# Kernel tuning notes

Hardware: AMD Instinct MI355X
Metric: run time of the kernel (lower is better)

Reference implementation:

```python
"""One inference step of a 4-layer hybrid streaming encoder trunk (chunk-causal, CHUNK=64).

Each layer (pre-RMSNorm residual sub-layers):
  1. parallel head groups: one combined input projection of rmsnorm(x), columns split into
     A) gated DeltaNet (4 heads, dk=dv=128, causal width-4 conv on q/k/v, per-head decay,
        per-token delta rule evaluated chunk by chunk, gated output RMSNorm),
     B) sliding-window GQA (4 q heads / 2 kv heads, hd=64, NoPE, QK-norm, learned sinks),
        query chunk c reads key chunks c-2..c (window 128 = 2 whole chunks + own chunk),
     C) short gated convolution y = Bg * conv3(Cg * h), 256 channels;
     the three group outputs (512 + 256 + 256) are concatenated into one output projection.
  2. cross-attention (4 heads, hd=256, QK-norm) into 256 memory tokens.
  3. ConvFFN: up-projection -> causal depthwise conv (width 3) -> SiLU gate -> down-projection.

Inputs: x_prompt (BATCH, SEQ, D), x_sample (DEC_BATCH, DEC_SEQ, D), mem_prompt (BATCH, 256, D),
  state_gdn (DEPTH, DEC_BATCH, 4, 128, 128), state_gdn_conv (DEPTH, DEC_BATCH, 3, 1536),
  cache_swa_k / cache_swa_v (DEPTH, DEC_BATCH, min(128, PAST_LEN), 2, 64),
  state_sc_conv (DEPTH, DEC_BATCH, 2, 256), cache_mem_k / cache_mem_v (DEPTH, DEC_BATCH, 256, 4, 256),
  state_ffn_conv (DEPTH, DEC_BATCH, 2, 2*D_FF), then the per-layer weights (leading DEPTH axis).

Returns (y_prompt (BATCH, SEQ, D), y_sample (DEC_BATCH, DEC_SEQ, D),
  p_state_gdn (DEPTH, BATCH, 4, 128, 128), p_state_gdn_conv (DEPTH, BATCH, 3, 1536),
  p_cache_swa_k, p_cache_swa_v (DEPTH, BATCH, min(128, SEQ), 2, 64),
  p_state_sc_conv (DEPTH, BATCH, 2, 256),
  p_cache_mem_k, p_cache_mem_v (DEPTH, BATCH, 256, 4, 256),
  p_state_ffn_conv (DEPTH, BATCH, 2, 2*D_FF),
  s_state_gdn (DEPTH, DEC_BATCH, 4, 128, 128), s_state_gdn_conv (DEPTH, DEC_BATCH, 3, 1536),
  s_swa_k_new, s_swa_v_new (DEPTH, DEC_BATCH, DEC_SEQ, 2, 64) [new rows for the window buffer],
  s_state_sc_conv (DEPTH, DEC_BATCH, 2, 256), s_state_ffn_conv (DEPTH, DEC_BATCH, 2, 2*D_FF)).
"""
import jax, jax.numpy as jnp
from jax import lax
import numpy as np

D_MODEL = 1024
BATCH = 2
SEQ = 8192
DEPTH = 4
DEC_BATCH = 16
DEC_SEQ = 16
PAST_LEN = 1024

CHUNK = 64
EPS = 1e-6
NEG_INF = -1e30
GDN_HEADS = 4
GDN_DK = 128
GDN_DV = 128
GDN_CONV = 4
GDN_QK = GDN_HEADS * GDN_DK
GDN_V = GDN_HEADS * GDN_DV
GDN_CONV_CH = 2 * GDN_QK + GDN_V
SWA_HEADS = 4
SWA_KV_HEADS = 2
SWA_GROUP = SWA_HEADS // SWA_KV_HEADS
SWA_HD = 64
WINDOW = 128
WIN_CHUNKS = WINDOW // CHUNK
SWA_Q = SWA_HEADS * SWA_HD
SWA_KV = SWA_KV_HEADS * SWA_HD
SC_WIDTH = 256
SC_CONV = 3
MEM_TOKENS = 256
MEM_HEADS = 4
MEM_HD = D_MODEL // MEM_HEADS
D_FF = 2816
FFN_CONV = 3
IN_SIZES = (GDN_CONV_CH, GDN_V, GDN_HEADS, GDN_HEADS, SWA_Q, SWA_KV, SWA_KV, SC_WIDTH, SC_WIDTH, SC_WIDTH)
D_IN = GDN_CONV_CH + GDN_V + 2 * GDN_HEADS + SWA_Q + 2 * SWA_KV + 3 * SC_WIDTH
MIX_WIDTH = GDN_V + SWA_Q + SC_WIDTH


def rmsnorm(x, g):
    xf = x.astype(jnp.float32)
    y = xf * lax.rsqrt(jnp.mean(xf * xf, axis=-1, keepdims=True) + EPS)
    return (y * g.astype(jnp.float32)).astype(x.dtype)


def l2norm(x):
    xf = x.astype(jnp.float32)
    return (xf * lax.rsqrt(jnp.sum(xf * xf, axis=-1, keepdims=True) + EPS)).astype(x.dtype)


def split_cols(a, sizes):
    out, o = [], 0
    for s in sizes:
        out.append(a[..., o:o + s])
        o += s
    return out


def causal_dwconv(x, buf, w):
    """x (B,T,C), buf (B,W-1,C) previous inputs (zeros = left padding), w (W,C).
    Returns y (B,T,C) and the last W-1 input rows."""
    W = w.shape[0]
    T = x.shape[1]
    xp = jnp.concatenate([buf.astype(x.dtype), x], axis=1)
    y = xp[:, 0:T] * w[0]
    for i in range(1, W):
        y = y + xp[:, i:i + T] * w[i]
    return y, xp[:, T:]


def gated_delta(q, k, v, g, beta, S0):
    """Per-token gated delta rule S_t = a_t (I - b_t k_t k_t^T) S_{t-1} + b_t k_t v_t^T, o_t = S_t^T q_t,
    evaluated chunk by chunk (WY form, exact). q,k (B,T,H,dk), v (B,T,H,dv), g (B,T,H) log-decay,
    beta (B,T,H), S0 (B,H,dk,dv). Returns o (B,T,H,dv) f32, S (B,H,dk,dv) f32."""
    B, T, H, dk = q.shape
    dv = v.shape[-1]
    C = CHUNK if T % CHUNK == 0 else T
    N = T // C

    def blk(a):
        a = a.reshape((B, N, C, H) + a.shape[3:])
        return jnp.moveaxis(a, (1, 3), (0, 2))

    qf, kf, vf = (blk(a).astype(jnp.float32) for a in (q, k, v))
    gc = jnp.cumsum(blk(g).astype(jnp.float32), axis=-1)
    bt = blk(beta).astype(jnp.float32)
    idx = jnp.arange(C)
    strict = idx[:, None] > idx[None, :]
    incl = idx[:, None] >= idx[None, :]
    diff = gc[..., :, None] - gc[..., None, :]
    dec_strict = jnp.exp(jnp.where(strict, diff, NEG_INF))
    dec_incl = jnp.exp(jnp.where(incl, diff, NEG_INF))
    kk = jnp.einsum('nbhid,nbhjd->nbhij', kf, kf)
    lower = bt[..., :, None] * kk * dec_strict + jnp.eye(C, dtype=jnp.float32)
    rhs = jnp.concatenate([bt[..., None] * vf, (bt * jnp.exp(gc))[..., None] * kf], axis=-1)
    sol = lax.linalg.triangular_solve(lower, rhs, left_side=True, lower=True, unit_diagonal=True)
    u0, wk = sol[..., :dv], sol[..., dv:]
    qk = jnp.einsum('nbhid,nbhjd->nbhij', qf, kf) * dec_incl
    qg = qf * jnp.exp(gc)[..., None]
    kd = kf * jnp.exp(gc[..., -1:] - gc)[..., None]
    gl = jnp.exp(gc[..., -1])

    def step(S, xs):
        u0c, wc, qkc, qgc, kdc, glc = xs
        u = u0c - jnp.einsum('bhck,bhkv->bhcv', wc, S)
        o = jnp.einsum('bhck,bhkv->bhcv', qgc, S) + jnp.einsum('bhij,bhjv->bhiv', qkc, u)
        S = glc[..., None, None] * S + jnp.einsum('bhck,bhcv->bhkv', kdc, u)
        return S, o

    S, o = lax.scan(step, S0.astype(jnp.float32), (u0, wk, qk, qg, kd, gl))
    o = jnp.moveaxis(o, (0, 2), (1, 3)).reshape(B, T, H, dv)
    return o, S


def sink_probs(s, sinks):
    """s (..., Hkv, G, Q, K) f32; sinks (SWA_HEADS,). Softmax with one extra learned sink logit per head."""
    sk = sinks.astype(jnp.float32).reshape(SWA_KV_HEADS, SWA_GROUP)[:, :, None, None]
    m = jnp.maximum(jnp.max(s, axis=-1, keepdims=True), sk)
    p = jnp.exp(s - m)
    return p / (jnp.sum(p, axis=-1, keepdims=True) + jnp.exp(sk - m))


def swa_prompt(q, k, v, sinks):
    """Banded chunk attention: query chunk c reads key chunks c-WIN_CHUNKS..c. q (B,T,Hq,hd), k/v (B,T,Hkv,hd)."""
    B, T = q.shape[:2]
    N = T // CHUNK
    qb = q.reshape(B, N, CHUNK, SWA_KV_HEADS, SWA_GROUP, SWA_HD)

    def band(a):
        ab = a.reshape(B, N, CHUNK, SWA_KV_HEADS, SWA_HD)
        ap = jnp.pad(ab, ((0, 0), (WIN_CHUNKS, 0), (0, 0), (0, 0), (0, 0)))
        return jnp.concatenate([ap[:, i:i + N] for i in range(WIN_CHUNKS + 1)], axis=2)

    kb, vb = band(k), band(v)
    key_chunk = jnp.arange(N)[:, None] + jnp.arange(WIN_CHUNKS + 1)[None, :] - WIN_CHUNKS
    valid = jnp.repeat(key_chunk >= 0, CHUNK, axis=1)
    s = jnp.einsum('bnqhgd,bnkhd->bnhgqk', qb, kb, preferred_element_type=jnp.float32) * (SWA_HD ** -0.5)
    s = jnp.where(valid[None, :, None, None, None, :], s, NEG_INF)
    p = sink_probs(s, sinks).astype(v.dtype)
    o = jnp.einsum('bnhgqk,bnkhd->bnqhgd', p, vb)
    return o.reshape(B, T, SWA_Q)


def swa_sample(q, k, v, k_past, v_past, sinks):
    """New frames form the start of a new chunk: they read the window buffer and each other."""
    B, T = q.shape[:2]
    qg = q.reshape(B, T, SWA_KV_HEADS, SWA_GROUP, SWA_HD)
    kk = jnp.concatenate([k_past.astype(k.dtype), k], axis=1)
    vv = jnp.concatenate([v_past.astype(v.dtype), v], axis=1)
    s = jnp.einsum('bqhgd,bkhd->bhgqk', qg, kk, preferred_element_type=jnp.float32) * (SWA_HD ** -0.5)
    p = sink_probs(s, sinks).astype(v.dtype)
    o = jnp.einsum('bhgqk,bkhd->bqhgd', p, vv)
    return o.reshape(B, T, SWA_Q)


def memory_kv(mem, lw):
    B, M, _ = mem.shape
    m = rmsnorm(mem, lw['mem_in_norm_g'])
    k = rmsnorm((m @ lw['w_mk']).reshape(B, M, MEM_HEADS, MEM_HD), lw['mem_k_norm_g'])
    v = (m @ lw['w_mv']).reshape(B, M, MEM_HEADS, MEM_HD)
    return k, v


def memory_attend(hn, mem_k, mem_v, lw):
    B, T, _ = hn.shape
    q = rmsnorm((hn @ lw['w_mq']).reshape(B, T, MEM_HEADS, MEM_HD), lw['mem_q_norm_g'])
    s = jnp.einsum('bqhd,bkhd->bhqk', q, mem_k.astype(q.dtype), preferred_element_type=jnp.float32) * (MEM_HD ** -0.5)
    p = jax.nn.softmax(s, axis=-1).astype(hn.dtype)
    o = jnp.einsum('bhqk,bkhd->bqhd', p, mem_v.astype(hn.dtype)).reshape(B, T, D_MODEL)
    return o @ lw['w_mo']


def trunk_layer(x, mem_k, mem_v, gdn_S0, gdn_buf, sc_buf, ffn_buf, swa_k_past, swa_v_past, lw):
    B, T, _ = x.shape
    xn = rmsnorm(x, lw['norm_mix_g'])
    (qkv_raw, z, a, b, sq, sk, sv, sc_b, sc_c, sc_h) = split_cols(xn @ lw['w_in'], IN_SIZES)
    qkv, gdn_buf_new = causal_dwconv(qkv_raw, gdn_buf, lw['w_gdn_conv'])
    qkv = jax.nn.silu(qkv)
    gq, gk, gv = split_cols(qkv, (GDN_QK, GDN_QK, GDN_V))
    gq = l2norm(gq.reshape(B, T, GDN_HEADS, GDN_DK)) * (GDN_DK ** -0.5)
    gk = l2norm(gk.reshape(B, T, GDN_HEADS, GDN_DK))
    gv = gv.reshape(B, T, GDN_HEADS, GDN_DV)
    log_decay = -jnp.exp(lw['gdn_a_log'].astype(jnp.float32)) * jax.nn.softplus(
        a.astype(jnp.float32) + lw['gdn_dt_bias'].astype(jnp.float32))
    beta = jax.nn.sigmoid(b.astype(jnp.float32))
    go, S = gated_delta(gq, gk, gv, log_decay, beta, gdn_S0)
    go = rmsnorm(go, lw['gdn_norm_g']) * jax.nn.silu(z.astype(jnp.float32).reshape(B, T, GDN_HEADS, GDN_DV))
    out_a = go.reshape(B, T, GDN_V).astype(x.dtype)
    sq = rmsnorm(sq.reshape(B, T, SWA_HEADS, SWA_HD), lw['swa_q_norm_g'])
    sk = rmsnorm(sk.reshape(B, T, SWA_KV_HEADS, SWA_HD), lw['swa_k_norm_g'])
    sv = sv.reshape(B, T, SWA_KV_HEADS, SWA_HD)
    if swa_k_past is None:
        out_b = swa_prompt(sq, sk, sv, lw['swa_sinks'])
    else:
        out_b = swa_sample(sq, sk, sv, swa_k_past, swa_v_past, lw['swa_sinks'])
    cu, sc_buf_new = causal_dwconv(sc_c * sc_h, sc_buf, lw['w_sc_conv'])
    out_c = sc_b * cu
    h = x + jnp.concatenate([out_a, out_b, out_c], axis=-1) @ lw['w_o']
    h = h + memory_attend(rmsnorm(h, lw['norm_mem_g']), mem_k, mem_v, lw)
    u, ffn_buf_new = causal_dwconv(rmsnorm(h, lw['norm_ffn_g']) @ lw['w_up'], ffn_buf, lw['w_ffn_conv'])
    ug, uv = split_cols(u, (D_FF, D_FF))
    h = h + (jax.nn.silu(ug) * uv) @ lw['w_down']
    return h, S.astype(x.dtype), gdn_buf_new, sc_buf_new, ffn_buf_new, sk, sv


def setup_inputs(seed: int = 0) -> dict:
    key = jax.random.key(seed)
    ks = iter(jax.random.split(key, 48))

    def nrm(shape, scale=1.0):
        return jax.random.normal(next(ks), shape, jnp.float32) * scale

    def dense(shape):
        return nrm(shape, shape[-2] ** -0.5)

    def gain(shape):
        return 1.0 + nrm(shape, 0.02)

    swa_buf = min(WINDOW, PAST_LEN)
    dt = jnp.exp(jax.random.uniform(next(ks), (DEPTH, GDN_HEADS), jnp.float32, np.log(1e-3), np.log(1e-1)))
    inputs = {
        'x_prompt': nrm((BATCH, SEQ, D_MODEL)),
        'x_sample': nrm((DEC_BATCH, DEC_SEQ, D_MODEL)),
        'mem_prompt': nrm((BATCH, MEM_TOKENS, D_MODEL)),
        'state_gdn': nrm((DEPTH, DEC_BATCH, GDN_HEADS, GDN_DK, GDN_DV), 0.1),
        'state_gdn_conv': nrm((DEPTH, DEC_BATCH, GDN_CONV - 1, GDN_CONV_CH)),
        'cache_swa_k': nrm((DEPTH, DEC_BATCH, swa_buf, SWA_KV_HEADS, SWA_HD)),
        'cache_swa_v': nrm((DEPTH, DEC_BATCH, swa_buf, SWA_KV_HEADS, SWA_HD)),
        'state_sc_conv': nrm((DEPTH, DEC_BATCH, SC_CONV - 1, SC_WIDTH)),
        'cache_mem_k': nrm((DEPTH, DEC_BATCH, MEM_TOKENS, MEM_HEADS, MEM_HD)),
        'cache_mem_v': nrm((DEPTH, DEC_BATCH, MEM_TOKENS, MEM_HEADS, MEM_HD)),
        'state_ffn_conv': nrm((DEPTH, DEC_BATCH, FFN_CONV - 1, 2 * D_FF)),
        'norm_mix_g': gain((DEPTH, D_MODEL)),
        'w_in': dense((DEPTH, D_MODEL, D_IN)),
        'w_gdn_conv': nrm((DEPTH, GDN_CONV, GDN_CONV_CH), GDN_CONV ** -0.5),
        'gdn_a_log': jnp.log(jax.random.uniform(next(ks), (DEPTH, GDN_HEADS), jnp.float32, 1.0, 16.0)),
        'gdn_dt_bias': dt + jnp.log(-jnp.expm1(-dt)),
        'gdn_norm_g': gain((DEPTH, GDN_DV)),
        'swa_q_norm_g': gain((DEPTH, SWA_HD)),
        'swa_k_norm_g': gain((DEPTH, SWA_HD)),
        'swa_sinks': nrm((DEPTH, SWA_HEADS), 0.5),
        'w_sc_conv': nrm((DEPTH, SC_CONV, SC_WIDTH), SC_CONV ** -0.5),
        'w_o': dense((DEPTH, MIX_WIDTH, D_MODEL)),
        'norm_mem_g': gain((DEPTH, D_MODEL)),
        'mem_in_norm_g': gain((DEPTH, D_MODEL)),
        'w_mq': dense((DEPTH, D_MODEL, D_MODEL)),
        'w_mk': dense((DEPTH, D_MODEL, D_MODEL)),
        'w_mv': dense((DEPTH, D_MODEL, D_MODEL)),
        'mem_q_norm_g': gain((DEPTH, MEM_HD)),
        'mem_k_norm_g': gain((DEPTH, MEM_HD)),
        'w_mo': dense((DEPTH, D_MODEL, D_MODEL)),
        'norm_ffn_g': gain((DEPTH, D_MODEL)),
        'w_up': dense((DEPTH, D_MODEL, 2 * D_FF)),
        'w_ffn_conv': nrm((DEPTH, FFN_CONV, 2 * D_FF), FFN_CONV ** -0.5),
        'w_down': dense((DEPTH, D_FF, D_MODEL)),
    }
    return inputs


def reference(x_prompt, x_sample, mem_prompt,
              state_gdn, state_gdn_conv, cache_swa_k, cache_swa_v, state_sc_conv,
              cache_mem_k, cache_mem_v, state_ffn_conv,
              norm_mix_g, w_in, w_gdn_conv, gdn_a_log, gdn_dt_bias, gdn_norm_g,
              swa_q_norm_g, swa_k_norm_g, swa_sinks, w_sc_conv, w_o,
              norm_mem_g, mem_in_norm_g, w_mq, w_mk, w_mv, mem_q_norm_g, mem_k_norm_g, w_mo,
              norm_ffn_g, w_up, w_ffn_conv, w_down):
    hp, hs = x_prompt, x_sample
    Bp, Tp, _ = x_prompt.shape
    keep = min(WINDOW, Tp)
    p_S, p_gb, p_sk, p_sv, p_sb, p_mk, p_mv, p_fb = [], [], [], [], [], [], [], []
    s_S, s_gb, s_sk, s_sv, s_sb, s_fb = [], [], [], [], [], []
    for l in range(DEPTH):
        lw = {
            'norm_mix_g': norm_mix_g[l], 'w_in': w_in[l], 'w_gdn_conv': w_gdn_conv[l],
            'gdn_a_log': gdn_a_log[l], 'gdn_dt_bias': gdn_dt_bias[l], 'gdn_norm_g': gdn_norm_g[l],
            'swa_q_norm_g': swa_q_norm_g[l], 'swa_k_norm_g': swa_k_norm_g[l], 'swa_sinks': swa_sinks[l],
            'w_sc_conv': w_sc_conv[l], 'w_o': w_o[l], 'norm_mem_g': norm_mem_g[l],
            'mem_in_norm_g': mem_in_norm_g[l], 'w_mq': w_mq[l], 'w_mk': w_mk[l], 'w_mv': w_mv[l],
            'mem_q_norm_g': mem_q_norm_g[l], 'mem_k_norm_g': mem_k_norm_g[l], 'w_mo': w_mo[l],
            'norm_ffn_g': norm_ffn_g[l], 'w_up': w_up[l], 'w_ffn_conv': w_ffn_conv[l], 'w_down': w_down[l],
        }
        mk, mv = memory_kv(mem_prompt, lw)
        dt_p = hp.dtype
        hp, S, gb, sb, fb, sk, sv = trunk_layer(
            hp, mk, mv,
            jnp.zeros((Bp, GDN_HEADS, GDN_DK, GDN_DV), dt_p),
            jnp.zeros((Bp, GDN_CONV - 1, GDN_CONV_CH), dt_p),
            jnp.zeros((Bp, SC_CONV - 1, SC_WIDTH), dt_p),
            jnp.zeros((Bp, FFN_CONV - 1, 2 * D_FF), dt_p),
            None, None, lw)
        p_S.append(S); p_gb.append(gb); p_sb.append(sb); p_fb.append(fb)
        p_sk.append(sk[:, Tp - keep:]); p_sv.append(sv[:, Tp - keep:])
        p_mk.append(mk); p_mv.append(mv)
        hs, S, gb, sb, fb, sk, sv = trunk_layer(
            hs, cache_mem_k[l], cache_mem_v[l], state_gdn[l], state_gdn_conv[l],
            state_sc_conv[l], state_ffn_conv[l], cache_swa_k[l], cache_swa_v[l], lw)
        s_S.append(S); s_gb.append(gb); s_sb.append(sb); s_fb.append(fb)
        s_sk.append(sk); s_sv.append(sv)
    y_prompt, y_sample = hp, hs
    p_state_gdn = jnp.stack(p_S)
    p_state_gdn_conv = jnp.stack(p_gb)
    p_cache_swa_k = jnp.stack(p_sk)
    p_cache_swa_v = jnp.stack(p_sv)
    p_state_sc_conv = jnp.stack(p_sb)
    p_cache_mem_k = jnp.stack(p_mk)
    p_cache_mem_v = jnp.stack(p_mv)
    p_state_ffn_conv = jnp.stack(p_fb)
    s_state_gdn = jnp.stack(s_S)
    s_state_gdn_conv = jnp.stack(s_gb)
    s_swa_k_new = jnp.stack(s_sk)
    s_swa_v_new = jnp.stack(s_sv)
    s_state_sc_conv = jnp.stack(s_sb)
    s_state_ffn_conv = jnp.stack(s_fb)
    return (y_prompt, y_sample,
            p_state_gdn, p_state_gdn_conv, p_cache_swa_k, p_cache_swa_v, p_state_sc_conv,
            p_cache_mem_k, p_cache_mem_v, p_state_ffn_conv,
            s_state_gdn, s_state_gdn_conv, s_swa_k_new, s_swa_v_new, s_state_sc_conv, s_state_ffn_conv)
```

## Files before the change

kernel.hip:

```cpp
#include <hip/hip_runtime.h>
#include <cstdio>
#include <cstdint>
template <int MSK> __device__ __forceinline__ float sw_xor(float v) { return __int_as_float(__builtin_amdgcn_ds_swizzle(__float_as_int(v), (MSK << 10) | 0x1f)); }
template <int MSK> __device__ __forceinline__ float xadd(float v) { return v + sw_xor<MSK>(v); }
template <int MSK> __device__ __forceinline__ float xmax(float v) { return fmaxf(v, sw_xor<MSK>(v)); }
__device__ __forceinline__ float xadd32(float v) { const auto rr = __builtin_amdgcn_permlane32_swap(__float_as_uint(v), __float_as_uint(v), false, false); return __uint_as_float(rr[0]) + __uint_as_float(rr[1]); }
__device__ __forceinline__ float xmax32(float v) { const auto rr = __builtin_amdgcn_permlane32_swap(__float_as_uint(v), __float_as_uint(v), false, false); return fmaxf(__uint_as_float(rr[0]), __uint_as_float(rr[1])); }
namespace pg8 {
#define PG8_LAS __attribute__((address_space(3)))
typedef unsigned short bf16_t;
typedef short bf16x8 __attribute__((ext_vector_type(8)));
typedef float f32x4 __attribute__((ext_vector_type(4)));
typedef unsigned u32x4 __attribute__((ext_vector_type(4)));
constexpr int BM = 256, BK = 64, HALF = 128, HTB = HALF * BK * 2  , STAGE_BYTES = 8 * HTB, NXCD = 8, WGM = 8;

__host__ __device__ __forceinline__ int lds_byte(int r, int c) { const int st = (r >> 4) * 2 + (c >> 5), rr = r & 15, cc = c & 31, ob = rr * 64 + cc * 2; return st * 1024 + (ob ^ (((ob >> 9) & 1) << 5)); }
__host__ __device__ __forceinline__ void stage_rc(int b, int& R, int& C) { const int st = b / 1024, sb = b % 1024, swz = sb ^ (((sb >> 9) & 1) << 5); R = (st >> 1) * 16 + swz / 64; C = (st & 1) * 32 + (swz % 64) / 2; }
__host__ __device__ __forceinline__ int perm32(int rho) { const int n = rho >> 4, i = rho & 15; return 8 * (i >> 2) + 4 * n + (i & 3); }

struct Unit { int pm, pn; };
struct Gemm { const bf16_t* A; const bf16_t* Bt; int M, N, K; };

struct StaticOrder {
    int nM, nN, nwg, G, c;
    __host__ __device__ void init(int M, int N, int G_, int c_) { nM = M / BM; nN = N / BM; nwg = nM * nN; G = G_; c = c_; }
    __host__ __device__ bool next(int i, Unit& u) const {
        const long L = (long)i * G + c; if (L >= nwg) return false;
        int wgid = (int)L; { const int q = nwg / NXCD, r = nwg % NXCD, xcd = wgid % NXCD, off = wgid / NXCD; wgid = (xcd < r ? xcd * (q + 1) : r * (q + 1) + (xcd - r) * q) + off; }
        const int nig = WGM * nN, gid = wgid / nig, fm = gid * WGM, gsz = (nM - fm) < WGM ? (nM - fm) : WGM;
        u.pm = fm + ((wgid % nig) % gsz); u.pn = (wgid % nig) / gsz; return true;
    }
    __device__ __forceinline__ void a_ready(const Unit&) const {}
    __device__ __forceinline__ void done(const Unit&) const {}
};

typedef unsigned u32x2 __attribute__((ext_vector_type(2)));
typedef float f32x2_t __attribute__((ext_vector_type(2))); typedef __bf16 bf16x2_t __attribute__((ext_vector_type(2)));
__device__ __forceinline__ unsigned cvt_pk_bf16(float lo, float hi) { f32x2_t v = {lo, hi}; bf16x2_t b = __builtin_convertvector(v, bf16x2_t); return __builtin_bit_cast(unsigned, b); }
__device__ __forceinline__ float row_scale16(const float* ss, int row, float inv_n) {
    const f32x4* p = (const f32x4*)(ss + (size_t)row * 16);
    const f32x4 a = p[0], b = p[1], c = p[2], d = p[3];
    const float s = (((a[0] + a[1]) + (a[2] + a[3])) + ((b[0] + b[1]) + (b[2] + b[3]))) + (((c[0] + c[1]) + (c[2] + c[3])) + ((d[0] + d[1]) + (d[2] + d[3])));
    return __builtin_amdgcn_rsqf(s * inv_n + 1e-6f);
}
__device__ __forceinline__ void row_scales8(const float* ss, int row0, int fq, float inv_n, float (&rs)[8]) {
    f32x4 v[8];
#pragma unroll
    for (int i = 0; i < 8; ++i) v[i] = *(const f32x4*)(ss + (size_t)(row0 + (i >> 2) * HALF + (i & 3) * 16) * 16 + 4 * fq);
#pragma unroll
    for (int i = 0; i < 8; ++i) { float s = (v[i][0] + v[i][1]) + (v[i][2] + v[i][3]); s = xadd<16>(s); s = xadd32(s); rs[i] = __builtin_amdgcn_rsqf(s * inv_n + 1e-6f); }
    asm volatile("" ::: "memory");
}
struct EpiProj {
    static constexpr bool PERM = true, AFTER_DRAIN = false;
    bf16_t* O; int ldc; const float* ss; float* AB; int ab_pn;
    __device__ __forceinline__ void operator()(const f32x4 (&acc)[2][2][4][2], const Unit& u, int wr, int wc, int fr, int fq) const {
        const int row0 = u.pm * BM + wr * 64 + fr, col0 = u.pn * BM + wc * 32 + 8 * fq;
        const bool abt = (u.pn == ab_pn) && (wc == 0) && (fq == 0);
        float rsv[8]; row_scales8(ss, row0, fq, 1.0f / 1024.0f, rsv);
#pragma unroll
        for (int ai = 0; ai < 2; ++ai)
#pragma unroll
            for (int m = 0; m < 4; ++m) { const int row = row0 + ai * HALF + m * 16; const float rs = rsv[ai * 4 + m];
                bf16_t* rowp = O + (size_t)row * ldc + col0;
#pragma unroll
                for (int bj = 0; bj < 2; ++bj) { const f32x4 v0 = acc[ai][bj][m][0] * rs, v1 = acc[ai][bj][m][1] * rs;
                    u32x4 w; w.x = cvt_pk_bf16(v0[0], v0[1]); w.y = cvt_pk_bf16(v0[2], v0[3]); w.z = cvt_pk_bf16(v1[0], v1[1]); w.w = cvt_pk_bf16(v1[2], v1[3]);
                    *(u32x4*)(rowp + bj * HALF) = w;
                    if (bj == 0 && abt) { *(f32x4*)(AB + (size_t)row * 8) = v0; *(f32x4*)(AB + (size_t)row * 8 + 4) = v1; } }
                if (m & 1) asm volatile("" ::: "memory"); }
    }
};
struct EpiResid {
    static constexpr bool PERM = true, AFTER_DRAIN = false;
    const float* Hin; bf16_t* HB; float* Y; float* ss;
    __device__ __forceinline__ void operator()(const f32x4 (&acc)[2][2][4][2], const Unit& u, int wr, int wc, int fr, int fq) const {
        const int row0 = u.pm * BM + wr * 64 + fr, col0 = u.pn * BM + wc * 32 + 8 * fq;
#pragma unroll
        for (int ai = 0; ai < 2; ++ai)
#pragma unroll
            for (int m = 0; m < 4; ++m) { const int row = row0 + ai * HALF + m * 16; const size_t off = (size_t)row * 1024 + col0; float q = 0.f;
#pragma unroll
                for (int bj = 0; bj < 2; ++bj) { const size_t o = off + bj * HALF; f32x4 h0, h1;
                    if (Hin) { h0 = *(const f32x4*)(Hin + o); h1 = *(const f32x4*)(Hin + o + 4); }
                    else { const u32x4 p = *(const u32x4*)(HB + o);
                        h0 = (f32x4){__uint_as_float(p.x << 16), __uint_as_float(p.x & 0xffff0000u), __uint_as_float(p.y << 16), __uint_as_float(p.y & 0xffff0000u)};
                        h1 = (f32x4){__uint_as_float(p.z << 16), __uint_as_float(p.z & 0xffff0000u), __uint_as_float(p.w << 16), __uint_as_float(p.w & 0xffff0000u)}; }
                    h0 = h0 + acc[ai][bj][m][0]; h1 = h1 + acc[ai][bj][m][1];
                    u32x4 w; w.x = cvt_pk_bf16(h0[0], h0[1]); w.y = cvt_pk_bf16(h0[2], h0[3]); w.z = cvt_pk_bf16(h1[0], h1[1]); w.w = cvt_pk_bf16(h1[2], h1[3]); *(u32x4*)(HB + o) = w;
                    if (Y) { *(f32x4*)(Y + o) = h0; *(f32x4*)(Y + o + 4) = h1; }
                    q += ((h0[0] * h0[0] + h0[1] * h0[1]) + (h0[2] * h0[2] + h0[3] * h0[3])) + ((h1[0] * h1[0] + h1[1] * h1[1]) + (h1[2] * h1[2] + h1[3] * h1[3])); }
                q = xadd<16>(q); q = xadd32(q);
                if (fq == 0) ss[(size_t)row * 16 + u.pn * 4 + wc] = q;
                if (m == 3) asm volatile("" ::: "memory"); }
    }
};
struct EpiQ {
    static constexpr bool PERM = true, AFTER_DRAIN = false;
    bf16_t* O; const float* ss; float* qss;
    __device__ __forceinline__ void operator()(const f32x4 (&acc)[2][2][4][2], const Unit& u, int wr, int wc, int fr, int fq) const {
        const int row0 = u.pm * BM + wr * 64 + fr, col0 = u.pn * BM + wc * 32 + 8 * fq;
        float rsv[8]; row_scales8(ss, row0, fq, 1.0f / 1024.0f, rsv);
#pragma unroll
        for (int ai = 0; ai < 2; ++ai)
#pragma unroll
            for (int m = 0; m < 4; ++m) { const int row = row0 + ai * HALF + m * 16; const float rs = rsv[ai * 4 + m];
                bf16_t* rowp = O + (size_t)row * 1024 + col0; float q = 0.f;
#pragma unroll
                for (int bj = 0; bj < 2; ++bj) { const f32x4 v0 = acc[ai][bj][m][0] * rs, v1 = acc[ai][bj][m][1] * rs;
                    u32x4 w; w.x = cvt_pk_bf16(v0[0], v0[1]); w.y = cvt_pk_bf16(v0[2], v0[3]); w.z = cvt_pk_bf16(v1[0], v1[1]); w.w = cvt_pk_bf16(v1[2], v1[3]);
                    *(u32x4*)(rowp + bj * HALF) = w;
                    q += ((v0[0] * v0[0] + v0[1] * v0[1]) + (v0[2] * v0[2] + v0[3] * v0[3])) + ((v1[0] * v1[0] + v1[1] * v1[1]) + (v1[2] * v1[2] + v1[3] * v1[3])); }
                q = xadd<16>(q); q = xadd32(q);
                if (fq == 0) qss[(size_t)row * 16 + u.pn * 4 + wc] = q;
                if (m & 1) asm volatile("" ::: "memory"); }
    }
};
struct EpiUp {
    static constexpr bool PERM = true, AFTER_DRAIN = false;
    bf16_t* G; bf16_t* U; const float* ss; const float* wf; float* pst; float* sst;
    __device__ __forceinline__ void operator()(const f32x4 (&acc)[2][2][4][2], const Unit& u, int wr, int wc, int fr, int fq) const {
        const int row0 = u.pm * BM + wr * 64 + fr, c = u.pn * HALF + wc * 32 + 8 * fq;
        float wg[3][8], wv[3][8];
#pragma unroll
        for (int d = 0; d < 3; ++d) { const f32x4 a0 = *(const f32x4*)(wf + d * 5632 + c), a1 = *(const f32x4*)(wf + d * 5632 + c + 4), b0 = *(const f32x4*)(wf + d * 5632 + 2816 + c), b1 = *(const f32x4*)(wf + d * 5632 + 2816 + c + 4);
#pragma unroll
            for (int j = 0; j < 4; ++j) { wg[d][j] = a0[j]; wg[d][4 + j] = a1[j]; wv[d][j] = b0[j]; wv[d][4 + j] = b1[j]; } }
        float pg[8], pv[8];
#pragma unroll
        for (int j = 0; j < 8; ++j) { pg[j] = 0.f; pv[j] = 0.f; }
#pragma unroll
        for (int ai = 0; ai < 2; ++ai)
#pragma unroll
            for (int m = 0; m < 4; ++m) { const int row = row0 + ai * HALF + m * 16; const float rs = row_scale16(ss, row, 1.0f / 1024.0f);
                float ug[8], uv[8];
#pragma unroll
                for (int j = 0; j < 4; ++j) { ug[j] = acc[ai][0][m][0][j] * rs; ug[4 + j] = acc[ai][0][m][1][j] * rs; uv[j] = acc[ai][1][m][0][j] * rs; uv[4 + j] = acc[ai][1][m][1][j] * rs; }
                const bool smp_ = (u.pm == 64);
                if ((fr < 2 && (m == 0 || smp_)) || (fr >= 14 && (m == 3 || smp_))) { bf16_t* up = U + (size_t)row * 5632 + c;
                    u32x4 w; w.x = cvt_pk_bf16(ug[0], ug[1]); w.y = cvt_pk_bf16(ug[2], ug[3]); w.z = cvt_pk_bf16(ug[4], ug[5]); w.w = cvt_pk_bf16(ug[6], ug[7]); *(u32x4*)up = w;
                    w.x = cvt_pk_bf16(uv[0], uv[1]); w.y = cvt_pk_bf16(uv[2], uv[3]); w.z = cvt_pk_bf16(uv[4], uv[5]); w.w = cvt_pk_bf16(uv[6], uv[7]); *(u32x4*)(up + 2816) = w;
                    float* st = nullptr;
                    if (fr >= 14) { if (u.pm == 64) st = sst + ((size_t)((row - 16384) >> 4) * 2 + (fr - 14)) * 5632 + c;
                                    else if ((row & 8191) >= 8190) st = pst + ((size_t)(row >> 13) * 2 + (fr - 14)) * 5632 + c; }
                    if (st) { *(f32x4*)st = (f32x4){ug[0], ug[1], ug[2], ug[3]}; *(f32x4*)(st + 4) = (f32x4){ug[4], ug[5], ug[6], ug[7]};
                              *(f32x4*)(st + 2816) = (f32x4){uv[0], uv[1], uv[2], uv[3]}; *(f32x4*)(st + 2820) = (f32x4){uv[4], uv[5], uv[6], uv[7]}; } }
                float o[8];
#pragma unroll
                for (int j = 0; j < 8; ++j) {
                    const float zg1 = (fr == 15) ? pg[j] : ug[j], zg2 = (fr >= 14) ? pg[j] : ug[j], zv1 = (fr == 15) ? pv[j] : uv[j], zv2 = (fr >= 14) ? pv[j] : uv[j];
                    const float g1 = __int_as_float(__builtin_amdgcn_update_dpp(0, __float_as_int(zg1), 0x121, 0xf, 0xf, true)), g2 = __int_as_float(__builtin_amdgcn_update_dpp(0, __float_as_int(zg2), 0x122, 0xf, 0xf, true));
                    const float v1 = __int_as_float(__builtin_amdgcn_update_dpp(0, __float_as_int(zv1), 0x121, 0xf, 0xf, true)), v2 = __int_as_float(__builtin_amdgcn_update_dpp(0, __float_as_int(zv2), 0x122, 0xf, 0xf, true));
                    const float yg = (wg[0][j] * g2 + wg[1][j] * g1) + wg[2][j] * ug[j], yv = (wv[0][j] * v2 + wv[1][j] * v1) + wv[2][j] * uv[j];
                    o[j] = (yg * __builtin_amdgcn_rcpf(1.0f + __expf(-yg))) * yv; }
                if (fr >= 2 || (m > 0 && !smp_)) { u32x4 w; w.x = cvt_pk_bf16(o[0], o[1]); w.y = cvt_pk_bf16(o[2], o[3]); w.z = cvt_pk_bf16(o[4], o[5]); w.w = cvt_pk_bf16(o[6], o[7]); *(u32x4*)(G + (size_t)row * 2816 + c) = w; }
#pragma unroll
                for (int j = 0; j < 8; ++j) { pg[j] = ug[j]; pv[j] = uv[j]; }
                if (m == 3) asm volatile("" ::: "memory"); }
    }
};
struct EpiMemKV {
    static constexpr bool PERM = false, AFTER_DRAIN = false;
    float* outK; float* outV; const float* rm; float* kss;
    __device__ __forceinline__ void operator()(const f32x4 (&acc)[2][2][4][2], const Unit& u, int wr, int wc, int fr, int fq) const {
        const int row0 = u.pm * BM + wr * 64 + fr, l = u.pn >> 3, j = u.pn & 7, col0 = (j & 3) * 256 + wc * 32 + 4 * fq;
        float* dst = (j < 4) ? outK : outV;
#pragma unroll
        for (int ai = 0; ai < 2; ++ai)
#pragma unroll
            for (int m = 0; m < 4; ++m) { const int row = row0 + ai * HALF + m * 16; const float rs = rm[row]; const size_t off = ((size_t)l * 512 + row) * 1024 + col0; float q = 0.f;
#pragma unroll
                for (int bj = 0; bj < 2; ++bj)
#pragma unroll
                    for (int n = 0; n < 2; ++n) { const f32x4 v = acc[ai][bj][m][n] * rs; *(f32x4*)(dst + off + bj * HALF + n * 16) = v;
                        q += (v[0] * v[0] + v[1] * v[1]) + (v[2] * v[2] + v[3] * v[3]); }
                q = xadd<16>(q); q = xadd32(q);
                if (j < 4 && fq == 0) kss[((size_t)l * 512 + row) * 16 + j * 4 + wc] = q; }
    }
};

template <class Epi, class Sched, bool ALIGN_EPI = false, bool SP2 = false>
__device__ __forceinline__ void gemm_phase(PG8_LAS unsigned char* lds, const Gemm g, const Sched& S, const Epi& E) {
    int tid_ = threadIdx.x; asm volatile("" : "+v"(tid_));
    const int tid = tid_, wid = __builtin_amdgcn_readfirstlane(tid >> 6), lane = tid & 63, wr = wid >> 2, wc = wid & 3, fr = lane & 15, fq = lane >> 4;
    const int K = g.K, nt = K / BK;
    unsigned voffA[2], voffB[2];
#pragma unroll
    for (int i = 0; i < 2; ++i) { int R, C; stage_rc(tid * 16 + i * 8192, R, C); const int Rb = Epi::PERM ? ((R & ~31) + perm32(R & 31)) : R;
        voffA[i] = (unsigned)(R * K + C) * 2u; voffB[i] = (unsigned)(Rb * K + C) * 2u; }
    const size_t kstep = (size_t)(BK * 2);
    const size_t hstep = (size_t)HALF * K * 2;
    const size_t tstep = 2 * hstep;
    const unsigned ldsw = (unsigned)wid * 1024u;
    const int aoff = lds_byte(wr * 64 + fr, fq * 8), boff = lds_byte(wc * 32 + fr, fq * 8);
#define PG8_SA(b, h) (((b) * 2 + (h)) * HTB)
#define PG8_SB(b, h) ((4 + (b) * 2 + (h)) * HTB)
#define PG8_STAGE(bufoff, gbase, voff) do { _Pragma("unroll") for (int _i = 0; _i < 2; ++_i) \
        __builtin_amdgcn_global_load_lds((const unsigned*)((const char*)(gbase) + (voff)[_i]), (PG8_LAS unsigned*)(lds + (bufoff) + ldsw + _i * 8192), 16, 0, 0); } while (0)
#define PG8_LDA(dst, b, h) do { _Pragma("unroll") for (int m = 0; m < 4; ++m) _Pragma("unroll") for (int k = 0; k < 2; ++k) dst[m][k] = *(const PG8_LAS bf16x8*)(lds + PG8_SA(b, h) + aoff + m * 2048 + k * 1024); } while (0)
#define PG8_LDB(dst, b, h) do { _Pragma("unroll") for (int n = 0; n < 2; ++n) _Pragma("unroll") for (int k = 0; k < 2; ++k) dst[n][k] = *(const PG8_LAS bf16x8*)(lds + PG8_SB(b, h) + boff + n * 2048 + k * 1024); } while (0)
#define PG8_MMA(ai, bj, At, Bt) do { __builtin_amdgcn_s_setprio(1); _Pragma("unroll") for (int m = 0; m < 4; ++m) _Pragma("unroll") for (int n = 0; n < 2; ++n) _Pragma("unroll") for (int k = 0; k < 2; ++k) \
        acc[ai][bj][m][n] = __builtin_amdgcn_mfma_f32_16x16x32_bf16(Bt[n][k], At[m][k], acc[ai][bj][m][n], 0, 0, 0); __builtin_amdgcn_s_setprio(0); } while (0)
#define PG8_WAIT_V(n) asm volatile("s_waitcnt vmcnt(" #n ")" ::: "memory")
#define PG8_WAIT_L(n) asm volatile("s_waitcnt lgkmcnt(" #n ")" ::: "memory")
#define PG8_BAR __builtin_amdgcn_s_barrier()
#define PG8_SCHED __builtin_amdgcn_sched_barrier(0)
    Unit cur, nxt; int ui = 0;
    if (!S.next(0, cur)) return;
    f32x4 acc[2][2][4][2];
#pragma unroll
    for (int a = 0; a < 2; ++a)
#pragma unroll
        for (int b = 0; b < 2; ++b)
#pragma unroll
            for (int m = 0; m < 4; ++m)
#pragma unroll
                for (int n = 0; n < 2; ++n) acc[a][b][m][n] = (f32x4){0.f, 0.f, 0.f, 0.f};
    bf16x8 At[4][2], B0[2][2], B1[2][2];
    const char* cA = (const char*)g.A + (size_t)cur.pm * tstep; const char* cB = (const char*)g.Bt + (size_t)cur.pn * tstep;
    S.a_ready(cur);
    if constexpr (SP2) {
        PG8_STAGE(PG8_SB(0, 0), cB, voffB); PG8_STAGE(PG8_SB(0, 1), cB + hstep, voffB); PG8_STAGE(PG8_SA(0, 0), cA, voffA); PG8_STAGE(PG8_SA(0, 1), cA + hstep, voffA);
        if (wr == 1) PG8_BAR;
        PG8_WAIT_V(2); PG8_BAR;
        PG8_STAGE(PG8_SB(1, 0), cB + kstep, voffB); PG8_STAGE(PG8_SA(1, 0), cA + kstep, voffA); PG8_STAGE(PG8_SB(1, 1), cB + hstep + kstep, voffB);
        PG8_WAIT_V(6); PG8_BAR;
    } else {
        PG8_STAGE(PG8_SB(0, 0), cB, voffB); PG8_STAGE(PG8_SA(0, 0), cA, voffA); PG8_STAGE(PG8_SB(0, 1), cB + hstep, voffB); PG8_STAGE(PG8_SA(0, 1), cA + hstep, voffA);
        if (wr == 1) PG8_BAR;
        PG8_WAIT_V(4); PG8_BAR;
        PG8_STAGE(PG8_SB(1, 0), cB + kstep, voffB); PG8_STAGE(PG8_SA(1, 0), cA + kstep, voffA); PG8_STAGE(PG8_SB(1, 1), cB + hstep + kstep, voffB);
        PG8_WAIT_V(6); PG8_BAR;
    }
    for (;;) {
        const bool has_next = S.next(ui + 1, nxt);
        const char* nA = has_next ? (const char*)g.A + (size_t)nxt.pm * tstep : cA; const char* nB = has_next ? (const char*)g.Bt + (size_t)nxt.pn * tstep : cB;
        for (int t = 0; t < nt; t += 2) {
            const bool last = (t == nt - 2);
            const char* a1 = cA + (size_t)(t + 1) * kstep;
            const char* a2 = last ? nA : cA + (size_t)(t + 2) * kstep; const char* b2 = last ? nB : cB + (size_t)(t + 2) * kstep;
            const char* a3 = a2 + kstep; const char* b3 = b2 + kstep;
            if (last && has_next) S.a_ready(nxt);
            if constexpr (SP2) {
            PG8_LDB(B0, 0, 0); PG8_LDB(B1, 0, 1); PG8_SCHED; PG8_LDA(At, 0, 0); PG8_STAGE(PG8_SA(1, 1), a1 + hstep, voffA);
            PG8_WAIT_V(8); PG8_WAIT_L(0); PG8_BAR; PG8_MMA(0, 0, At, B0); PG8_MMA(0, 1, At, B1); PG8_BAR; PG8_SCHED;
            PG8_LDA(At, 0, 1); PG8_STAGE(PG8_SB(0, 0), b2, voffB); PG8_STAGE(PG8_SB(0, 1), b2 + hstep, voffB); PG8_STAGE(PG8_SA(0, 0), a2, voffA);
            PG8_WAIT_V(8); PG8_WAIT_L(0); PG8_BAR; PG8_MMA(1, 0, At, B0); PG8_MMA(1, 1, At, B1); PG8_BAR; PG8_SCHED;
            PG8_LDB(B0, 1, 0); PG8_LDB(B1, 1, 1); PG8_SCHED; PG8_LDA(At, 1, 0); PG8_STAGE(PG8_SA(0, 1), a2 + hstep, voffA);
            PG8_WAIT_V(8); PG8_WAIT_L(0); PG8_BAR; PG8_MMA(0, 0, At, B0); PG8_MMA(0, 1, At, B1); PG8_BAR; PG8_SCHED;
            PG8_LDA(At, 1, 1); PG8_STAGE(PG8_SB(1, 0), b3, voffB); PG8_STAGE(PG8_SB(1, 1), b3 + hstep, voffB); PG8_STAGE(PG8_SA(1, 0), a3, voffA);
            PG8_WAIT_V(8); PG8_WAIT_L(0); PG8_BAR; PG8_MMA(1, 0, At, B0); PG8_MMA(1, 1, At, B1); PG8_BAR; PG8_SCHED;
            } else {
            PG8_LDB(B0, 0, 0); PG8_SCHED; PG8_LDA(At, 0, 0); PG8_STAGE(PG8_SA(1, 1), a1 + hstep, voffA);
            PG8_WAIT_L(8); PG8_BAR; PG8_WAIT_L(0); PG8_MMA(0, 0, At, B0); PG8_BAR; PG8_SCHED;
            PG8_LDB(B1, 0, 1); PG8_STAGE(PG8_SB(0, 0), b2, voffB);
            PG8_BAR; PG8_WAIT_L(0); PG8_MMA(0, 1, At, B1); PG8_BAR;
            PG8_LDA(At, 0, 1); PG8_STAGE(PG8_SA(0, 0), a2, voffA);
            PG8_BAR; PG8_WAIT_L(0); PG8_MMA(1, 0, At, B0); PG8_BAR; PG8_SCHED;
            PG8_STAGE(PG8_SB(0, 1), b2 + hstep, voffB);
            PG8_WAIT_V(6); PG8_BAR; PG8_MMA(1, 1, At, B1); PG8_BAR;
            PG8_LDB(B0, 1, 0); PG8_SCHED; PG8_LDA(At, 1, 0); PG8_STAGE(PG8_SA(0, 1), a2 + hstep, voffA);
            PG8_WAIT_L(8); PG8_BAR; PG8_WAIT_L(0); PG8_MMA(0, 0, At, B0); PG8_BAR; PG8_SCHED;
            PG8_LDB(B1, 1, 1); PG8_STAGE(PG8_SB(1, 0), b3, voffB);
            PG8_BAR; PG8_WAIT_L(0); PG8_MMA(0, 1, At, B1); PG8_BAR;
            PG8_LDA(At, 1, 1); PG8_STAGE(PG8_SA(1, 0), a3, voffA);
            PG8_BAR; PG8_WAIT_L(0); PG8_MMA(1, 0, At, B0); PG8_BAR; PG8_SCHED;
            PG8_STAGE(PG8_SB(1, 1), b3 + hstep, voffB);
            PG8_WAIT_V(6); PG8_BAR; PG8_MMA(1, 1, At, B1); PG8_BAR;
            }
        }
        if constexpr (ALIGN_EPI) { if (wr == 0) PG8_BAR; }
        if constexpr (!Epi::AFTER_DRAIN) { E(acc, cur, wr, wc, fr, fq); S.done(cur); }
        if (!has_next) break;
#pragma unroll
        for (int a = 0; a < 2; ++a)
#pragma unroll
            for (int b = 0; b < 2; ++b)
#pragma unroll
                for (int m = 0; m < 4; ++m)
#pragma unroll
                    for (int n = 0; n < 2; ++n) acc[a][b][m][n] = (f32x4){0.f, 0.f, 0.f, 0.f};
        cur = nxt; cA = nA; cB = nB; ++ui;
        if constexpr (ALIGN_EPI) { if (wr == 1) PG8_BAR; }
    }
    PG8_WAIT_V(0);
    if constexpr (!ALIGN_EPI) { if (wr == 0) PG8_BAR; }
    PG8_BAR;
    if constexpr (Epi::AFTER_DRAIN) { E.fused(acc, cur, wr, wc, fr, fq, lds, wid, lane); S.done(cur); }
#undef PG8_SA
#undef PG8_SB
#undef PG8_STAGE
#undef PG8_LDA
#undef PG8_LDB
#undef PG8_MMA
#undef PG8_WAIT_V
#undef PG8_WAIT_L
#undef PG8_BAR
#undef PG8_SCHED
}
}
constexpr int NWAVES = 8;
constexpr int DM = 1024, BATCH = 2, SEQ = 8192, DEPTH = 4, DECB = 16, DECS = 16;
constexpr int MP = BATCH * SEQ, MS = DECB * DECS, M = MP + MS;
constexpr int NPROJ = 3584, DFF = 2816, NUP = 2 * DFF;
constexpr int PC_Z = 1536, PC_SQ = 2048, PC_SK = 2304, PC_SV = 2432, PC_SCB = 2560, PC_SCC = 2816, PC_SCH = 3072, PC_AB = 3328;
constexpr float EPS = 1e-6f;
enum { I_XP = 0, I_XS, I_MEM, I_SGDN, I_SGCONV, I_CSK, I_CSV, I_SSC, I_CMK, I_CMV, I_SFFN, I_NMIX, I_WIN, I_WGCONV, I_ALOG, I_DTB, I_GNG, I_SQG, I_SKG, I_SINK,
       I_WSC, I_WO, I_NMEM, I_NMIN, I_WMQ, I_WMK, I_WMV, I_MQG, I_MKG, I_WMO, I_NFFN, I_WUP, I_WFC, I_WDN, N_IN };
constexpr size_t O_Y = 0, O_PSG = 17039360, O_PGC = 17563648, O_PSK = 17600512, O_PSV = 17731584, O_PSC = 17862656, O_PMK = 17866752, O_PMV = 19963904, O_PFC = 22061056,
                 O_SSG = 22151168, O_SGC = 26345472, O_SSK = 26640384, O_SSV = 26771456, O_SSC = 26902528, O_SFC = 26935296, O_END = 27656192;

constexpr size_t MiB = 1u << 20;
constexpr size_t WS_CTL = 0, CTL_ZERO_BYTES = 1 * MiB;
constexpr size_t WS_WB0 = 2 * MiB, WS_WB1 = 32 * MiB;
constexpr size_t WB_WIN = 0, WB_WO = 7 * MiB, WB_WMQ = 9 * MiB, WB_WMO = 11 * MiB, WB_WUP = 13 * MiB, WB_WDN = 24 * MiB;
constexpr size_t WS_HB = 62 * MiB;
constexpr size_t WS_BIG = 96 * MiB;
constexpr size_t WS_WMKV = WS_BIG + 120 * MiB;
constexpr size_t WS_GREG = 275 * MiB;
constexpr size_t WS_MIX = WS_GREG, WS_QATT = WS_GREG + 33 * MiB, WS_OBUF = WS_GREG + 66 * MiB;
constexpr size_t WS_GDN = 365 * MiB;
constexpr int NITEM = 1088;
constexpr size_t WS_WKN = WS_GDN, WS_QG = WS_GDN + 17 * MiB, WS_KDT = WS_GDN + 34 * MiB, WS_U0L = WS_GDN + 51 * MiB, WS_QKM = WS_GDN + 68 * MiB, WS_GL = WS_GDN + 77 * MiB;
constexpr size_t WS_ATT = WS_GDN;
constexpr size_t WS_MEMK = 443 * MiB, WS_MEMVT = 447 * MiB;
constexpr size_t WS_MB = 451 * MiB;
constexpr size_t WS_SS = 452 * MiB, WS_QSS = 454 * MiB;
constexpr size_t WS_AB = 456 * MiB;
constexpr size_t WS_KSS = 457 * MiB;
constexpr size_t WS_RM = WS_KSS + 256 * 1024;
constexpr size_t WS_END = 458 * MiB;
static_assert((size_t)NITEM * 16384 <= 17 * MiB && (size_t)NITEM * 8192 <= 9 * MiB, "gdn operand buffers");
static_assert((size_t)M * NUP * 2 <= WS_GREG - WS_BIG && (size_t)M * DFF * 2 <= WS_GDN - WS_GREG && (size_t)M * NPROJ * 2 <= 120 * MiB, "ws map");
constexpr int CW_BAR = 4096;

constexpr int RING_OFF = 0, RING_BYTES = 131072;
constexpr int LDSCTL_OFF = 143360, MISC_OFF = LDSCTL_OFF + 320;
constexpr int LDS_BYTES = 147456;

#define GAS __attribute__((address_space(1)))
#define LAS __attribute__((address_space(3)))
typedef unsigned short bf16;
typedef unsigned v4u __attribute__((ext_vector_type(4)));
typedef unsigned v2u __attribute__((ext_vector_type(2)));
typedef float f32x4 __attribute__((ext_vector_type(4)));
typedef short bf16x8 __attribute__((ext_vector_type(8)));
#define LDS_WAIT() asm volatile("s_waitcnt lgkmcnt(0)" ::: "memory")
#define VM_WAIT() asm volatile("s_waitcnt vmcnt(0)" ::: "memory")
__device__ __forceinline__ unsigned pk2(float lo, float hi) { return pg8::cvt_pk_bf16(lo, hi); }
__device__ __forceinline__ bf16 f2bf(float f) { return (bf16)(pk2(f, 0.f) & 0xffffu); }
__device__ __forceinline__ float bf2f(bf16 b) { return __uint_as_float((unsigned)b << 16); }
__device__ __forceinline__ float bflo(unsigned w) { return __uint_as_float(w << 16); }
__device__ __forceinline__ float bfhi(unsigned w) { return __uint_as_float(w & 0xffff0000u); }
__device__ __forceinline__ float silu_f(float y) { return y * __builtin_amdgcn_rcpf(1.0f + __expf(-y)); }
__device__ __forceinline__ bf16x8 mk8(unsigned a, unsigned b, unsigned c, unsigned d) { v4u t; t.x = a; t.y = b; t.z = c; t.w = d; return __builtin_bit_cast(bf16x8, t); }
template <class T> __device__ __forceinline__ T* launder_g(T* p) { unsigned long long v = (unsigned long long)p; asm volatile("" : "+v"(v)); return (T*)(GAS T*)v; }
typedef unsigned long long u64;
__device__ __forceinline__ void st_wt16(void* p, bf16x8 v) {
    const v4u t = __builtin_bit_cast(v4u, v);
    asm volatile("global_store_dwordx4 %0, %1, off sc1\n\ts_nop 1" :: "v"((GAS unsigned char*)p), "v"(t) : "memory");
}
__device__ __forceinline__ f32x4 mfma16(bf16x8 a, bf16x8 b, f32x4 c) { return __builtin_amdgcn_mfma_f32_16x16x32_bf16(a, b, c, 0, 0, 0); }
struct Args { const float* in[N_IN]; float* out; unsigned char* ws; int ph_lo, ph_hi; };
#define FA Frame& F, const Args& A
#define CAS __attribute__((address_space(4)))
#define INP(k) (*(const float* const CAS*)(F.kp + 8 * (k)))
#define XB_TMO      128
#define XB_XCNT(j)  (256  + 64 * (j))
#define XB_XSUB(j)  (1280 + 64 * (j))
#define XB_XGEN(j)  (2304 + 64 * (j))
#define XB_TOP      3328
#define XB_TOPGEN   3392
#define XCD_BAR_WORDS 3456
#define XB_SPIN_CAP (1u << 21)

__device__ __forceinline__ unsigned xb_ld(unsigned* p)              { return __hip_atomic_load(p, __ATOMIC_RELAXED, __HIP_MEMORY_SCOPE_AGENT); }
__device__ __forceinline__ unsigned xb_add(unsigned* p, unsigned v) { return __hip_atomic_fetch_add(p, v, __ATOMIC_RELAXED, __HIP_MEMORY_SCOPE_AGENT); }
__device__ __forceinline__ unsigned xb_xcc_id() { return (unsigned)__builtin_amdgcn_s_getreg((3 << 11) | 20) & 0xFu; }
#define XB_SPIN(cond, bar) do { unsigned _sp = 0; while (cond) { __builtin_amdgcn_s_sleep(1); \
    if ((++_sp & 255u) == 0u) { if (xb_ld(&(bar)[XB_TMO])) break; if (_sp > XB_SPIN_CAP) { atomicAdd(&(bar)[XB_TMO], 1u); break; } } } } while (0)

struct XcdBarrier {
    unsigned* bar; unsigned x;
    volatile LAS unsigned* st;
};

__device__ __forceinline__ XcdBarrier xcd_barrier_post(unsigned* bar, volatile LAS unsigned* st) {
    XcdBarrier b; b.bar = bar; b.x = xb_xcc_id(); b.st = st;
    if (threadIdx.x == 0) (void)xb_add(&bar[XB_XCNT(b.x)], 1u);
    return b;
}
__device__ __forceinline__ void xcd_barrier_complete(unsigned* bar, unsigned x, unsigned& nloc, unsigned& nx) {
    const unsigned G = gridDim.x * gridDim.y * gridDim.z;
    unsigned sum, cnt, mine, sp = 0u;
    for (;;) {
        sum = 0u; cnt = 0u; mine = 0u;
#pragma unroll
        for (unsigned j = 0; j < 16; ++j) { const unsigned c = xb_ld(&bar[XB_XCNT(j)]); sum += c; cnt += (c > 0u) ? 1u : 0u; mine = (j == x) ? c : mine; }
        if (sum == G) break;
        __builtin_amdgcn_s_sleep(1);
        if ((++sp & 255u) == 0u) { if (xb_ld(&bar[XB_TMO])) break; if (sp > XB_SPIN_CAP) { atomicAdd(&bar[XB_TMO], 1u); break; } }
    }
    nloc = mine > 0u ? mine : 1u; nx = cnt > 0u ? cnt : 1u;
}

__device__ __forceinline__ void xcd_barrier(const XcdBarrier& b) {
    asm volatile("s_waitcnt vmcnt(0)" ::: "memory");
    __syncthreads();
    if (threadIdx.x == 0) {
        unsigned* bar = b.bar;
        __builtin_amdgcn_s_waitcnt(0);
        unsigned nloc = b.st[0], nx = b.st[1];
        if (nloc == 0u) { xcd_barrier_complete(bar, b.x, nloc, nx); b.st[0] = nloc; b.st[1] = nx; }
        const unsigned old = xb_add(&bar[XB_XSUB(b.x)], 1u);
        const unsigned gen = old / nloc;
        if (old + 1u == (gen + 1u) * nloc) {
            __builtin_amdgcn_fence(__ATOMIC_RELEASE, "agent");
            asm volatile("s_waitcnt vmcnt(0)" ::: "memory");
            const unsigned og = xb_add(&bar[XB_TOP], 1u);
            const unsigned tg = og / nx;
            if (og + 1u == (tg + 1u) * nx) xb_add(&bar[XB_TOPGEN], 1u);
            else XB_SPIN(xb_ld(&bar[XB_TOPGEN]) == tg, bar);
            __builtin_amdgcn_fence(__ATOMIC_ACQUIRE, "agent");
            xb_add(&bar[XB_XGEN(b.x)], 1u);
            asm volatile("s_waitcnt vmcnt(0)" ::: "memory");
        } else {
            XB_SPIN(xb_ld(&bar[XB_XGEN(b.x)]) == gen, bar);
            __builtin_amdgcn_fence(__ATOMIC_ACQUIRE, "agent");
            asm volatile("s_waitcnt vmcnt(0)" ::: "memory");
        }
    }
    __syncthreads();
}
struct Frame {
    LAS unsigned char* lds;
    volatile LAS unsigned* MISC;
    unsigned* ctl;
    int tid, lane, wave;
    int G, bid;

    float* out; unsigned char* ws;
    const __attribute__((address_space(4))) char* kp;
};

__device__ __forceinline__ float wave_sum(float v) {
    v = xadd<1>(v); v = xadd<2>(v); v = xadd<4>(v); v = xadd<8>(v); v = xadd<16>(v); v = xadd32(v);
    return v;
}
__device__ __forceinline__ unsigned char* wbuf(Frame& F, int l) { return F.ws + ((l & 1) ? WS_WB1 : WS_WB0); }

__device__ __forceinline__ void conv_item(const float* W, int N, int K, bf16* WT, const float* gain, int colmode, int nblk, LAS float* scr, int item, int lane) {
    const int kb = item / nblk, nb = item - kb * nblk, k0 = 64 * kb, n0 = 32 * nb;
    const int nd = n0 + (lane & 31);
    int ns = nd;
    if (colmode == 1) ns = (nd < 2048) ? nd : ((nd < 3328) ? nd + 8 : ((nd < 3336) ? nd - 1280 : -1));
    if (colmode == 2) { const int pn_ = nd >> 8, wi_ = nd & 255; ns = (wi_ < 128) ? (128 * pn_ + wi_) : (2816 + 128 * pn_ + (wi_ - 128)); }
    float wv_[32];
    const float* wp_ = W + (size_t)(k0 + (lane >> 5)) * N + (ns >= 0 ? ns : 0);
#pragma unroll
    for (int i = 0; i < 32; ++i) wv_[i] = (ns >= 0) ? wp_[(size_t)(2 * i) * N] : 0.f;
#pragma unroll
    for (int i = 0; i < 32; ++i) { const int kk = 2 * i + (lane >> 5); float v = wv_[i]; if (gain) v *= gain[k0 + kk]; scr[kk * 33 + (lane & 31)] = v; }
    LDS_WAIT(); asm volatile("" ::: "memory");
    const int c = lane & 7;
#pragma unroll
    for (int j = 0; j < 4; ++j) { const int n = (lane >> 3) + 8 * j; const LAS float* s = scr + (8 * c) * 33 + n;
        v4u o; o.x = pk2(s[0 * 33], s[1 * 33]); o.y = pk2(s[2 * 33], s[3 * 33]); o.z = pk2(s[4 * 33], s[5 * 33]); o.w = pk2(s[6 * 33], s[7 * 33]);
        *(v4u*)(WT + (size_t)(n0 + n) * K + k0 + 8 * c) = o; }
    LDS_WAIT(); asm volatile("" ::: "memory");
}
constexpr int CI_WIN = 16 * 112, CI_SQ = 16 * 32, CI_WUP = 16 * 176, CI_WDN = 44 * 32, CI_LAYER = CI_WIN + 3 * CI_SQ + CI_WUP + CI_WDN;
__device__ __forceinline__ void conv_layer_item(FA, int l, int r, LAS float* scr) {
    unsigned char* wb = wbuf(F, l);
    if (r < CI_WIN) { conv_item(INP(I_WIN) + (size_t)l * 1024 * 3336, 3336, 1024, (bf16*)(wb + WB_WIN), INP(I_NMIX) + l * 1024, 1, 112, scr, r, F.lane); return; } r -= CI_WIN;
    if (r < CI_SQ) { conv_item(INP(I_WO) + (size_t)l * 1024 * 1024, 1024, 1024, (bf16*)(wb + WB_WO), nullptr, 0, 32, scr, r, F.lane); return; } r -= CI_SQ;
    if (r < CI_SQ) { conv_item(INP(I_WMQ) + (size_t)l * 1024 * 1024, 1024, 1024, (bf16*)(wb + WB_WMQ), INP(I_NMEM) + l * 1024, 0, 32, scr, r, F.lane); return; } r -= CI_SQ;
    if (r < CI_SQ) { conv_item(INP(I_WMO) + (size_t)l * 1024 * 1024, 1024, 1024, (bf16*)(wb + WB_WMO), nullptr, 0, 32, scr, r, F.lane); return; } r -= CI_SQ;
    if (r < CI_WUP) { conv_item(INP(I_WUP) + (size_t)l * 1024 * 5632, 5632, 1024, (bf16*)(wb + WB_WUP), INP(I_NFFN) + l * 1024, 2, 176, scr, r, F.lane); return; } r -= CI_WUP;
    conv_item(INP(I_WDN) + (size_t)l * 2816 * 1024, 1024, 2816, (bf16*)(wb + WB_WDN), nullptr, 0, 32, scr, r, F.lane);
}

__device__ __forceinline__ void p_prologue(FA) {
    LAS float* scr = (LAS float*)(F.lds + RING_OFF + F.wave * 16384);
    const int gw = F.bid * NWAVES + F.wave, NGW = F.G * NWAVES;
    for (int it = gw; it < CI_LAYER + 8 * CI_SQ; it += NGW) {
        if (it < CI_LAYER) { conv_layer_item(F, A, 0, it, scr); continue; }
        const int r = it - CI_LAYER, mat = r / CI_SQ, item = r - mat * CI_SQ, l = mat >> 1;
        const float* W = ((mat & 1) ? INP(I_WMV) : INP(I_WMK)) + (size_t)l * 1024 * 1024;
        conv_item(W, 1024, 1024, (bf16*)(F.ws + WS_WMKV) + (size_t)mat * 1024 * 1024, INP(I_NMIN) + l * 1024, 0, 32, scr, item, F.lane);
    }
    bf16* HB = (bf16*)(F.ws + WS_HB); float* SS = (float*)(F.ws + WS_SS);
    for (int m = gw; m < M + 512; m += NGW) {
        const bool ismem = m >= M; const int r = ismem ? m - M : m;
        const float* src = ismem ? INP(I_MEM) + (size_t)r * 1024 : (r < MP ? INP(I_XP) + (size_t)r * 1024 : INP(I_XS) + (size_t)(r - MP) * 1024);
        const f32x4* xr = (const f32x4*)src + F.lane;
        f32x4 v[4]; float s = 0.f;
#pragma unroll
        for (int j = 0; j < 4; ++j) { v[j] = xr[64 * j]; s += (v[j].x * v[j].x + v[j].y * v[j].y) + (v[j].z * v[j].z + v[j].w * v[j].w); }
        s = wave_sum(s);
        bf16* brow = ismem ? (bf16*)(F.ws + WS_MB) + (size_t)r * 1024 : HB + (size_t)r * 1024;
#pragma unroll
        for (int j = 0; j < 4; ++j) { v2u w; w.x = pk2(v[j].x, v[j].y); w.y = pk2(v[j].z, v[j].w); *((v2u*)brow + F.lane + 64 * j) = w;
            }
        if (ismem) { if (F.lane == 0) ((float*)(F.ws + WS_RM))[r] = 1.0f / sqrtf(s * (1.0f / 1024.0f) + EPS); }
        else if (F.lane < 16) SS[(size_t)r * 16 + F.lane] = (F.lane == 0) ? s : 0.f;
    }
}

__device__ __forceinline__ void memkv_fix_row(FA, int t) {
    const int l = t >> 9, row = t & 511, b = row >> 8, key = row & 255, lane = F.lane, head = lane >> 4;
    float* kb = F.out + O_PMK + ((size_t)l * 512 + row) * 1024 + lane * 16;
    const float* vb = F.out + O_PMV + ((size_t)l * 512 + row) * 1024 + lane * 16;
    const float* kss = (const float*)(F.ws + WS_KSS) + ((size_t)l * 512 + row) * 16 + head * 4;
    const f32x4 q = *(const f32x4*)kss;
    const float rk = 1.0f / sqrtf(((q[0] + q[1]) + (q[2] + q[3])) * (1.0f / 256.0f) + EPS);
    const float* g = INP(I_MKG) + l * 256 + (lane & 15) * 16;
    bf16* mk = (bf16*)(F.ws + WS_MEMK) + ((size_t)l * 512 + row) * 1024 + lane * 16;
    const int keyp = (key & ~31) | (((key >> 2) & 3) << 3) | (((key >> 4) & 1) << 2) | (key & 3);
    bf16* mvt = (bf16*)(F.ws + WS_MEMVT) + ((size_t)((l * 2 + b) * 4 + head) * 256 + (lane & 15) * 16) * 256 + keyp;
#pragma unroll
    for (int j = 0; j < 4; ++j) {
        f32x4 k = *(const f32x4*)(kb + 4 * j); const f32x4 gg = *(const f32x4*)(g + 4 * j);
        k = k * rk * gg; *(f32x4*)(kb + 4 * j) = k;
        v2u w; w.x = pk2(k[0], k[1]); w.y = pk2(k[2], k[3]); *(v2u*)(mk + 4 * j) = w;
        const f32x4 v = *(const f32x4*)(vb + 4 * j);
        mvt[(size_t)(4 * j + 0) * 256] = f2bf(v[0]); mvt[(size_t)(4 * j + 1) * 256] = f2bf(v[1]); mvt[(size_t)(4 * j + 2) * 256] = f2bf(v[2]); mvt[(size_t)(4 * j + 3) * 256] = f2bf(v[3]);
    }
}
constexpr int GP_QL = 0, GP_KL = 17408, GP_LM = 34816, GP_XT = 0  , GP_GC = 51456, GP_BETA = 51712, GP_EG = 51968, GP_DG = 52224, GP_RQ = 52480, GP_RK = 52736, GP_SQP = 52992, GP_RHS = 53760, GP_QGT = 119296;
__device__ __forceinline__ void gdn_prep_item(FA, int l, int it, unsigned* prev_ready) {
    const int tid = F.tid, lane = F.lane, wave = F.wave;
    const bool samp = it >= 1024;
    const int h = it & 3, sb = samp ? ((it - 1024) >> 2) : (it >> 9), c = samp ? 0 : ((it >> 2) & 127);
    const int ntok = samp ? 16 : 64;
    const int row0 = samp ? (MP + sb * 16) : (sb * SEQ + c * 64);
    const bf16* PROJ = (const bf16*)(F.ws + WS_BIG);
    LAS bf16* QL = (LAS bf16*)(F.lds + GP_QL); LAS bf16* KL = (LAS bf16*)(F.lds + GP_KL); LAS float* LM = (LAS float*)(F.lds + GP_LM);
    LAS float* GC = (LAS float*)(F.lds + GP_GC); LAS float* BETA = (LAS float*)(F.lds + GP_BETA); LAS float* EG = (LAS float*)(F.lds + GP_EG); LAS float* DG = (LAS float*)(F.lds + GP_DG);
    LAS float* RQ = (LAS float*)(F.lds + GP_RQ); LAS float* RK = (LAS float*)(F.lds + GP_RK); LAS float* SQP = (LAS float*)(F.lds + GP_SQP); LAS float* RHS = (LAS float*)(F.lds + GP_RHS); LAS bf16* QGT = (LAS bf16*)(F.lds + GP_QGT);
    bf16* WKN = (bf16*)(F.ws + WS_WKN) + (size_t)it * 8192; bf16* QG = (bf16*)(F.ws + WS_QG) + (size_t)it * 8192; bf16* KDT = (bf16*)(F.ws + WS_KDT) + (size_t)it * 8192;
    bf16* U0L = (bf16*)(F.ws + WS_U0L) + (size_t)it * 8192; bf16* QKM = (bf16*)(F.ws + WS_QKM) + (size_t)it * 4096; float* GL = (float*)(F.ws + WS_GL);
    const int kind = tid >> 7, ch = tid & 127;
    LAS bf16* XT = (LAS bf16*)(F.lds + GP_XT);
    v4u xr[7];
#pragma unroll
    for (int k = 0; k < 7; ++k) { const int idx = tid + 512 * k, r = idx / 48, sg = idx - r * 48; xr[k] = (v4u){0u, 0u, 0u, 0u};
        if (idx < 67 * 48 && r < 3 + ntok && (r >= 3 || (!samp && c > 0))) xr[k] = *(const v4u*)(PROJ + (size_t)(row0 - 3 + r) * NPROJ + (sg >> 4) * 512 + h * 128 + (sg & 15) * 8); }
    float w0 = 0.f, w1 = 0.f, w2 = 0.f, w3 = 0.f;
    if (kind < 3) { const float* wc = INP(I_WGCONV) + (size_t)l * 4 * 1536 + kind * 512 + h * 128 + ch; w0 = wc[0]; w1 = wc[1536]; w2 = wc[2 * 1536]; w3 = wc[3 * 1536]; }
    if (wave == 6) {
        const int i = lane; float g = 0.f, be = 0.f;
        if (i < ntok) { const float* ab = (const float*)(F.ws + WS_AB) + (size_t)(row0 + i) * 8;
            const float x = ab[h] + INP(I_DTB)[l * 4 + h]; const float ex = __expf(x); const float sp = (x > 20.f) ? x : ((x < -8.f) ? ex : __logf(1.0f + ex));
            g = -__expf(INP(I_ALOG)[l * 4 + h]) * sp; be = 1.0f / (1.0f + __expf(-ab[4 + h])); }
        float gc = g;
#pragma unroll
        for (int o = 1; o < 64; o <<= 1) { EG[i] = gc; LDS_WAIT(); asm volatile("" ::: "memory"); const float t = EG[(i - o) & 63]; LDS_WAIT(); asm volatile("" ::: "memory"); if (i >= o) gc += t; }
        EG[i] = gc; LDS_WAIT(); asm volatile("" ::: "memory");
        const float gtot = EG[63]; LDS_WAIT(); asm volatile("" ::: "memory");
        GC[i] = gc; BETA[i] = be; EG[i] = __expf(gc); DG[i] = __expf(gtot - gc);
        if (lane == 63) __hip_atomic_store(GL + it, __expf(gtot), __ATOMIC_RELAXED, __HIP_MEMORY_SCOPE_AGENT);
    }
#pragma unroll
    for (int k = 0; k < 7; ++k) { const int idx = tid + 512 * k; if (idx < 67 * 48) *(LAS v4u*)(F.lds + GP_XT + idx * 16) = xr[k]; }
    asm volatile("s_waitcnt vmcnt(0)" ::: "memory");
    __syncthreads();
    if (prev_ready && tid == 0) __hip_atomic_store(prev_ready, 1u, __ATOMIC_RELAXED, __HIP_MEMORY_SCOPE_AGENT);
    float val[64];
    if (kind < 3) {
        const int gch = kind * 512 + h * 128 + ch;
        const LAS bf16* xt = XT + kind * 128 + ch;
        float xm3 = bf2f(xt[0]), xm2 = bf2f(xt[384]), xm1 = bf2f(xt[768]);
        if (samp) { const float* st = INP(I_SGCONV) + ((size_t)(l * 16 + sb) * 3) * 1536 + gch; xm3 = st[0]; xm2 = st[1536]; xm1 = st[2 * 1536]; }
#pragma unroll
        for (int i = 0; i < 64; ++i) {
            float x = 0.f, v = 0.f;
            if (i < ntok) { x = bf2f(xt[(i + 3) * 384]); const float y = (w0 * xm3 + w1 * xm2) + (w2 * xm1 + w3 * x); v = silu_f(y); }
            val[i] = v; xm3 = xm2; xm2 = xm1; xm1 = x;
            if (i == 15 && samp) { float* o = F.out + O_SGC + ((size_t)(l * 16 + sb) * 3) * 1536 + gch; o[0] = xm3; o[1536] = xm2; o[2 * 1536] = xm1; }
            if (i == 63 && !samp && c == 127) { float* o = F.out + O_PGC + ((size_t)(l * 2 + sb) * 3) * 1536 + gch; o[0] = xm3; o[1536] = xm2; o[2 * 1536] = xm1; }
        }
        if (kind < 2) {
            LAS float* T = (LAS float*)(F.lds + GP_RHS) + (size_t)(kind * 64) * 132 + ch;
#pragma unroll
            for (int i = 0; i < 64; ++i) T[i * 132] = val[i] * val[i];
        }
    } else {
#pragma unroll
        for (int i = 0; i < 64; ++i) val[i] = 0.f;
    }
    __syncthreads();
    { const int p = tid >> 2, qd = tid & 3;
      const LAS float* T = (const LAS float*)(F.lds + GP_RHS) + (size_t)p * 132 + 32 * qd;
      float s = 0.f;
#pragma unroll
      for (int j = 0; j < 8; ++j) { const f32x4 v = *(const LAS f32x4*)(T + 4 * j); s += (v[0] + v[1]) + (v[2] + v[3]); }
      s = xadd<1>(s); s = xadd<2>(s);
      if (qd == 0) { if (p < 64) RQ[p] = (1.0f / sqrtf(s + EPS)) * 0.08838834764831845f; else RK[p - 64] = 1.0f / sqrtf(s + EPS); } }
    __syncthreads();
    if (kind == 0) {
#pragma unroll
        for (int i = 0; i < 64; ++i) { const float qn = val[i] * RQ[i]; QL[i * 136 + ch] = f2bf(qn); QGT[i * 128 + ch] = f2bf(qn * EG[i]); }
    } else if (kind == 1) {
        bf16* kdp = launder_g(KDT + (size_t)ch * 64);
#pragma unroll
        for (int i8 = 0; i8 < 8; ++i8) { float kd[8];
#pragma unroll
            for (int j = 0; j < 8; ++j) { const int i = i8 * 8 + j; const float kn = val[i] * RK[i]; KL[i * 136 + ch] = f2bf(kn); kd[j] = kn * DG[i]; RHS[i * 256 + ch] = BETA[i] * EG[i] * kn; }
            { const int s_ = i8 >> 2, a_ = (i8 >> 1) & 1, g_ = 2 * (i8 & 1);
              v2u o0, o1; o0.x = pk2(kd[0], kd[1]); o0.y = pk2(kd[2], kd[3]); o1.x = pk2(kd[4], kd[5]); o1.y = pk2(kd[6], kd[7]);
              __hip_atomic_store((u64*)(kdp + 32 * s_ + 8 * g_ + 4 * a_), (u64)o0.x | ((u64)o0.y << 32), __ATOMIC_RELAXED, __HIP_MEMORY_SCOPE_AGENT);
              __hip_atomic_store((u64*)(kdp + 32 * s_ + 8 * (g_ + 1) + 4 * a_), (u64)o1.x | ((u64)o1.y << 32), __ATOMIC_RELAXED, __HIP_MEMORY_SCOPE_AGENT); } }
    } else if (kind == 2) {
#pragma unroll
        for (int i = 0; i < 64; ++i) RHS[i * 256 + 128 + ch] = BETA[i] * val[i];
    }
    __syncthreads();
    {
        const int rt = wave & 3, g = lane >> 4, n = lane & 15;
        LAS bf16* As = (wave < 4) ? KL : QL;
        f32x4 acc[4];
#pragma unroll
        for (int t = 0; t < 4; ++t) acc[t] = (f32x4){0.f, 0.f, 0.f, 0.f};
#pragma unroll
        for (int s = 0; s < 4; ++s) { const bf16x8 a = *(const LAS bf16x8*)(As + (16 * rt + n) * 136 + 32 * s + 8 * g);
#pragma unroll
            for (int t = 0; t < 4; ++t) { const bf16x8 b = *(const LAS bf16x8*)(KL + (16 * t + n) * 136 + 32 * s + 8 * g); acc[t] = mfma16(a, b, acc[t]); } }
#pragma unroll
        for (int t = 0; t < 4; ++t) { const int j = 16 * t + n; const float gj = GC[j];
#pragma unroll
            for (int r = 0; r < 4; ++r) { const int i = 16 * rt + 4 * g + r; const float d = __expf(fminf(GC[i] - gj, 0.f));
                if (wave < 4) LM[i * 64 + j] = (i > j) ? BETA[i] * acc[t][r] * d : 0.f;
                else acc[t][r] = (i >= j) ? acc[t][r] * d : 0.f; } }
        __syncthreads();
        if (wave >= 4) {
#pragma unroll
            for (int t = 0; t < 4; ++t)
#pragma unroll
                for (int r = 0; r < 4; ++r) QL[(16 * rt + 4 * g + r) * 64 + 16 * t + n] = f2bf(acc[t][r]); }
    }
    const bool solver = (kind == 1 || kind == 2);
    float x[64];
    if (solver) {
#pragma unroll
        for (int i = 0; i < 32; ++i) x[i] = RHS[i * 256 + (tid - 128)];
#pragma unroll
        for (int i = 0; i < 32; ++i) {
            float p[4] = {0.f, 0.f, 0.f, 0.f};
#pragma unroll
            for (int j4 = 0; j4 < (i + 3) / 4; ++j4) { const f32x4 lv = *(const LAS f32x4*)(LM + i * 64 + 4 * j4);
#pragma unroll
                for (int jj = 0; jj < 4; ++jj) if (4 * j4 + jj < i) p[jj] += lv[jj] * x[4 * j4 + jj]; }
            x[i] = x[i] - ((p[0] + p[1]) + (p[2] + p[3]));
            RHS[i * 256 + (tid - 128)] = x[i];
            if (i & 1) asm volatile("" ::: "memory");
        }
    }
    __syncthreads();
    { const int g = lane >> 4, n = lane & 15;
#pragma unroll
      for (int q = 0; q < 4; ++q) { const int nt = 2 * wave + (q & 1), mt = q >> 1;
          LAS float* cp = RHS + (32 + 16 * mt + 4 * g) * 256 + 16 * nt + n;
          f32x4 c = (f32x4){cp[0], cp[256], cp[512], cp[768]};
#pragma unroll
          for (int ks = 0; ks < 8; ++ks) c = __builtin_amdgcn_mfma_f32_16x16x4f32(-LM[(32 + 16 * mt + n) * 64 + 4 * ks + g], RHS[(4 * ks + g) * 256 + 16 * nt + n], c, 0, 0, 0);
          cp[0] = c[0]; cp[256] = c[1]; cp[512] = c[2]; cp[768] = c[3]; } }
    __syncthreads();
    if (solver) {
#pragma unroll
        for (int i = 32; i < 64; ++i) x[i] = RHS[i * 256 + (tid - 128)];
#pragma unroll
        for (int i = 32; i < 64; ++i) {
            float p[4] = {0.f, 0.f, 0.f, 0.f};
#pragma unroll
            for (int j4 = 8; j4 < (i + 3) / 4; ++j4) { const f32x4 lv = *(const LAS f32x4*)(LM + i * 64 + 4 * j4);
#pragma unroll
                for (int jj = 0; jj < 4; ++jj) if (4 * j4 + jj < i) p[jj] += lv[jj] * x[4 * j4 + jj]; }
            x[i] = x[i] - ((p[0] + p[1]) + (p[2] + p[3]));
            if (i & 1) asm volatile("" ::: "memory");
        }
        if (kind == 1) {
            const int pos = (ch & ~31) | (((ch >> 2) & 3) << 3) | (((ch >> 4) & 1) << 2) | (ch & 3);
#pragma unroll
            for (int i = 0; i < 64; ++i) KL[i * 128 + pos] = f2bf(-x[i]);
        } else {
            const int ws_ = ch >> 4, n = ch & 15; bf16* u0p = launder_g(U0L + ((size_t)(ws_ * 4) * 64 + n) * 4);
#pragma unroll
            for (int t = 0; t < 4; ++t)
#pragma unroll
                for (int g = 0; g < 4; ++g) __hip_atomic_store((u64*)(u0p + (t * 64 + 16 * g) * 4), (u64)pk2(x[16 * t + 4 * g], x[16 * t + 4 * g + 1]) | ((u64)pk2(x[16 * t + 4 * g + 2], x[16 * t + 4 * g + 3]) << 32), __ATOMIC_RELAXED, __HIP_MEMORY_SCOPE_AGENT);
        }
    }
    __syncthreads();
    { const LAS unsigned char* qgt = F.lds + GP_QGT; const LAS unsigned char* wkt = F.lds + GP_KL; const LAS unsigned char* qkt = F.lds + GP_QL;
#pragma unroll
      for (int k = 0; k < 2; ++k) { const int o = (tid + 512 * k) * 16;
          st_wt16((unsigned char*)QG + o, *(const LAS bf16x8*)(qgt + o)); st_wt16((unsigned char*)WKN + o, *(const LAS bf16x8*)(wkt + o)); }
      st_wt16((unsigned char*)QKM + tid * 16, *(const LAS bf16x8*)(qkt + tid * 16)); }
    __syncthreads();
}

constexpr int SC_WK = 0, SC_KD = 17408, SC_BUF = 35840;
constexpr int CW_QH = 60032, CW_SDONE = 61056;
constexpr int CW_READY = 32768, CW_PROG = CW_READY + 8 * 1024;
constexpr size_t WS_SB = WS_QATT, WS_UB = WS_QATT + 34 * MiB;
static_assert((size_t)NITEM * 32768 <= 34 * MiB && WS_UB + (size_t)NITEM * 16384 <= WS_GREG + 90 * MiB, "SB/UB fit");
struct ScanStage { v4u R[4]; v2u U0n[4]; float gln; };
__device__ __forceinline__ void sc_load(FA, ScanStage& st, int it, int tid, int w, int lane) {
    const int r4 = tid >> 4, c4 = tid & 15, r3 = tid >> 3, c3 = tid & 7;
    const bf16* wk_ = (const bf16*)(F.ws + WS_WKN) + (size_t)it * 8192; const bf16* kd_ = (const bf16*)(F.ws + WS_KDT) + (size_t)it * 8192; const bf16* u0_ = (const bf16*)(F.ws + WS_U0L) + (size_t)it * 8192;
    st.R[0] = *(const v4u*)(wk_ + r4 * 128 + c4 * 8); st.R[1] = *(const v4u*)(wk_ + (r4 + 32) * 128 + c4 * 8);
    st.R[2] = *(const v4u*)(kd_ + r3 * 64 + c3 * 8); st.R[3] = *(const v4u*)(kd_ + (r3 + 64) * 64 + c3 * 8);
#pragma unroll
    for (int t = 0; t < 4; ++t) st.U0n[t] = *(const v2u*)(u0_ + ((size_t)(w * 4 + t) * 64 + lane) * 4);
    { int z_ = 0; asm volatile("" : "+v"(z_));
      st.gln = ((const float*)(F.ws + WS_GL))[it + z_]; }
}
__device__ __forceinline__ void sc_store(FA, const ScanStage& st, int buf, int tid) {
    const int r4 = tid >> 4, c4 = tid & 15, r3 = tid >> 3, c3 = tid & 7;
    LAS unsigned char* b_ = F.lds + buf * SC_BUF;
    *(LAS v4u*)(b_ + SC_WK + r4 * 272 + c4 * 16) = st.R[0]; *(LAS v4u*)(b_ + SC_WK + (r4 + 32) * 272 + c4 * 16) = st.R[1];
    *(LAS v4u*)(b_ + SC_KD + r3 * 144 + c3 * 16) = st.R[2]; *(LAS v4u*)(b_ + SC_KD + (r3 + 64) * 144 + c3 * 16) = st.R[3];
}
__device__ __forceinline__ void sc_chunk(FA, f32x4 (&S)[8], const v2u (&U0c)[4], float gl, int buf, int it, int w, int lane) {
    const int g = lane >> 4, n = lane & 15;
    const LAS unsigned char* b = F.lds + buf * SC_BUF;
    const unsigned fa = (unsigned)(n * 272 + g * 8), fk = (unsigned)(n * 144 + g * 8);
    unsigned char* sbp = F.ws + WS_SB + (((size_t)it * 8 + w) * 4 * 64 + lane) * 16;
    unsigned char* ubp = F.ws + WS_UB + (((size_t)it * 8 + w) * 2 * 64 + lane) * 16;
    bf16x8 Sb[4];
#pragma unroll
    for (int s = 0; s < 4; ++s) { Sb[s] = mk8(pk2(S[2 * s][0], S[2 * s][1]), pk2(S[2 * s][2], S[2 * s][3]), pk2(S[2 * s + 1][0], S[2 * s + 1][1]), pk2(S[2 * s + 1][2], S[2 * s + 1][3])); st_wt16(sbp + s * 1024, Sb[s]); }
    const unsigned fa2 = (unsigned)(n * 272 + g * 16), fk2 = (unsigned)(n * 144 + g * 16);
    bf16x8 fr[2][4];
    f32x4 U[4];
#pragma unroll
    for (int t = 0; t < 4; ++t) U[t] = (f32x4){bflo(U0c[t].x), bfhi(U0c[t].x), bflo(U0c[t].y), bfhi(U0c[t].y)};
#pragma unroll
    for (int hh = 0; hh < 2; ++hh) {
#pragma unroll
        for (int s = 0; s < 2; ++s)
#pragma unroll
            for (int t = 0; t < 4; ++t) fr[s][t] = *(const LAS bf16x8*)(b + SC_WK + fa2 + t * (16 * 272) + (2 * hh + s) * 64);
        __builtin_amdgcn_sched_barrier(0);
#pragma unroll
        for (int s = 0; s < 2; ++s)
#pragma unroll
            for (int t = 0; t < 4; ++t) U[t] = mfma16(fr[s][t], Sb[2 * hh + s], U[t]);
        __builtin_amdgcn_sched_barrier(0);
    }
#pragma unroll
    for (int t = 0; t < 8; ++t) S[t] = S[t] * gl;
    bf16x8 Ub[2];
#pragma unroll
    for (int s = 0; s < 2; ++s) {
#pragma unroll
        for (int t = 0; t < 8; ++t) fr[t >> 2][t & 3] = *(const LAS bf16x8*)(b + SC_KD + fk2 + t * (16 * 144) + s * 64);
        __builtin_amdgcn_sched_barrier(0);
        if (s == 0) {
#pragma unroll
            for (int q = 0; q < 2; ++q) { Ub[q] = mk8(pk2(U[2 * q][0], U[2 * q][1]), pk2(U[2 * q][2], U[2 * q][3]), pk2(U[2 * q + 1][0], U[2 * q + 1][1]), pk2(U[2 * q + 1][2], U[2 * q + 1][3])); st_wt16(ubp + q * 1024, Ub[q]); }
        }
#pragma unroll
        for (int t = 0; t < 8; ++t) S[t] = mfma16(fr[t >> 2][t & 3], Ub[s], S[t]);
        __builtin_amdgcn_sched_barrier(0);
    }
}
__device__ __forceinline__ void sc_wait_ready(const unsigned* flags, int cnt, int lane) {
    unsigned spins = 0;
    for (;;) {
        unsigned v = 1u; if (lane < cnt) v = __hip_atomic_load(flags + lane, __ATOMIC_RELAXED, __HIP_MEMORY_SCOPE_AGENT);
        if (__all(v != 0u)) break;
        __builtin_amdgcn_s_sleep(4);
        if (++spins > (1u << 20)) break;
    }
    __builtin_amdgcn_fence(__ATOMIC_ACQUIRE, "agent");
    asm volatile("s_waitcnt vmcnt(0)" ::: "memory");
}
__device__ __forceinline__ void gdn_scan_prompt(FA, int l, int sbk, int fl) {
    const int tid = F.tid, lane = F.lane, wv = F.wave, g = lane >> 4, n = lane & 15;
    const int seq = sbk >> 1, half = sbk & 1; const bool cw = wv < 4; const int w = half * 4 + (wv & 3);
    const int b = seq >> 2, h = seq & 3, it0 = b * 512 + h;
    const unsigned* ready = F.ctl + CW_READY + fl * 1024 + seq * 128;
    unsigned* prog = F.ctl + CW_PROG + ((fl * 8 + seq) * 2 + half) * 64;
    f32x4 S[8];
#pragma unroll
    for (int t = 0; t < 8; ++t) S[t] = (f32x4){0.f, 0.f, 0.f, 0.f};
    if (wv == 0) sc_wait_ready(ready, 9, lane);
    __syncthreads();
    ScanStage s0, s1, s2;
    v2u U0c[4]; float gl;
#define SC_ISSUE(K, ST) do { const int k_ = (K); if (k_ < 128) { \
        if ((k_ & 7) == 1 && k_ > 1) { if (wv == 0) sc_wait_ready(ready + k_, (128 - k_) < 8 ? (128 - k_) : 8, lane); __syncthreads(); } \
        sc_load(F, A, ST, it0 + k_ * 4, tid, w, lane); } } while (0)
#define SC_STEP(C, ST) do { const int c_ = (C); if (c_ < 128) { \
        if (cw) sc_chunk(F, A, S, U0c, gl, c_ & 1, it0 + c_ * 4, w, lane); \
        if (c_ + 1 < 128) { sc_store(F, A, ST, (c_ + 1) & 1, tid); _Pragma("unroll") for (int t = 0; t < 4; ++t) U0c[t] = ST.U0n[t]; gl = ST.gln; SC_ISSUE(c_ + 4, ST); } \
        __syncthreads(); \
        if (tid == 0 && c_ >= 3 && c_ + 1 < 128) __hip_atomic_store(prog, (unsigned)(c_ - 2), __ATOMIC_RELAXED, __HIP_MEMORY_SCOPE_AGENT); } } while (0)
    sc_load(F, A, s0, it0, tid, w, lane); sc_store(F, A, s0, 0, tid);
#pragma unroll
    for (int t = 0; t < 4; ++t) U0c[t] = s0.U0n[t];
    gl = s0.gln;
    SC_ISSUE(1, s1); SC_ISSUE(2, s2); SC_ISSUE(3, s0);
    __syncthreads();
    for (int c = 0; c < 128; c += 3) { SC_STEP(c, s1); SC_STEP(c + 1, s2); SC_STEP(c + 2, s0); }
#undef SC_ISSUE
#undef SC_STEP
    asm volatile("s_waitcnt vmcnt(0)" ::: "memory");
    __syncthreads();
    if (tid == 0) __hip_atomic_store(prog, 128u, __ATOMIC_RELAXED, __HIP_MEMORY_SCOPE_AGENT);
    float* Sout = F.out + O_PSG + ((size_t)(l * 2 + b) * 4 + h) * 16384;
    if (cw) {
#pragma unroll
    for (int t = 0; t < 8; ++t)
#pragma unroll
        for (int r = 0; r < 4; ++r) Sout[(size_t)(16 * t + 4 * g + r) * 128 + 16 * w + n] = S[t][r];
    }
}
constexpr int OI_QG = 0, OI_QK = 17408, OI_OT = 26624;
struct OPre { v4u z0, z1; };
__device__ __forceinline__ void gdn_o_pre(FA, int it, int row0, int ntok, int h, OPre& P) {
    const int tid = F.tid; const int r3 = tid >> 3, c3 = tid & 7;
    P.z0 = (v4u){0u, 0u, 0u, 0u}; P.z1 = (v4u){0u, 0u, 0u, 0u};
    if (r3 < ntok) { const bf16* zp = (const bf16*)(F.ws + WS_BIG) + ((size_t)row0 + r3) * NPROJ + PC_Z + h * 128 + c3 * 16; P.z0 = *(const v4u*)zp; P.z1 = *(const v4u*)(zp + 8); }
}
__device__ __forceinline__ void gdn_o_item(FA, int l, int it, int row0, int ntok, int h, const OPre& P) {
    const int tid = F.tid, lane = F.lane, w = F.wave, g = lane >> 4, n = lane & 15;
    { const int r4 = tid >> 4, c4 = tid & 15, r3 = tid >> 3, c3 = tid & 7;
      const bf16* qg_ = (const bf16*)(F.ws + WS_QG) + (size_t)it * 8192; const bf16* qk_ = (const bf16*)(F.ws + WS_QKM) + (size_t)it * 4096;
      const v4u a0 = *(const v4u*)(qg_ + r4 * 128 + c4 * 8), a1 = *(const v4u*)(qg_ + (r4 + 32) * 128 + c4 * 8), a2 = *(const v4u*)(qk_ + r3 * 64 + c3 * 8);
      *(LAS v4u*)(F.lds + OI_QG + r4 * 272 + c4 * 16) = a0; *(LAS v4u*)(F.lds + OI_QG + (r4 + 32) * 272 + c4 * 16) = a1; *(LAS v4u*)(F.lds + OI_QK + r3 * 144 + c3 * 16) = a2; }
    const unsigned char* sbp = F.ws + WS_SB + (((size_t)it * 8 + w) * 4 * 64 + lane) * 16;
    const unsigned char* ubp = F.ws + WS_UB + (((size_t)it * 8 + w) * 2 * 64 + lane) * 16;
    bf16x8 Sb[4], Ub[2];
#pragma unroll
    for (int s = 0; s < 4; ++s) Sb[s] = *(const bf16x8*)(sbp + s * 1024);
#pragma unroll
    for (int s = 0; s < 2; ++s) Ub[s] = *(const bf16x8*)(ubp + s * 1024);
    __syncthreads();
    const unsigned fa = (unsigned)(n * 272 + g * 8), fk = (unsigned)(n * 144 + g * 8);
    f32x4 O[4];
#pragma unroll
    for (int t = 0; t < 4; ++t) O[t] = (f32x4){0.f, 0.f, 0.f, 0.f};
#pragma unroll
    for (int s = 0; s < 4; ++s)
#pragma unroll
        for (int t = 0; t < 4; ++t) { const LAS unsigned char* p = F.lds + OI_QG + fa + t * (16 * 272) + s * 64; const v2u a0 = *(const LAS v2u*)p, a1 = *(const LAS v2u*)(p + 32);
            O[t] = mfma16(mk8(a0.x, a0.y, a1.x, a1.y), Sb[s], O[t]); }
#pragma unroll
    for (int s = 0; s < 2; ++s)
#pragma unroll
        for (int t = 0; t < 4; ++t) { const LAS unsigned char* p = F.lds + OI_QK + fk + t * (16 * 144) + s * 64; const v2u a0 = *(const LAS v2u*)p, a1 = *(const LAS v2u*)(p + 32);
            O[t] = mfma16(mk8(a0.x, a0.y, a1.x, a1.y), Ub[s], O[t]); }
    LAS float* OT = (LAS float*)(F.lds + OI_OT);
#pragma unroll
    for (int t = 0; t < 4; ++t)
#pragma unroll
        for (int r = 0; r < 4; ++r) OT[(16 * t + 4 * g + r) * 132 + 16 * w + n] = O[t][r];
    __syncthreads();
    { const int r = tid >> 3, c0 = (tid & 7) * 16;
      float o[16]; float ss = 0.f;
#pragma unroll
      for (int j = 0; j < 4; ++j) { const f32x4 v = *(const LAS f32x4*)(OT + r * 132 + c0 + 4 * j); o[4 * j] = v[0]; o[4 * j + 1] = v[1]; o[4 * j + 2] = v[2]; o[4 * j + 3] = v[3]; ss += (v[0] * v[0] + v[1] * v[1]) + (v[2] * v[2] + v[3] * v[3]); }
      ss = xadd<1>(ss); ss = xadd<2>(ss); ss = xadd<4>(ss);
      if (r < ntok) {
          const float rn = __builtin_amdgcn_rsqf(ss * (1.0f / 128.0f) + EPS);
          const size_t row = (size_t)row0 + r;
          const v4u z0 = P.z0, z1 = P.z1;
          const float z[16] = {bflo(z0.x), bfhi(z0.x), bflo(z0.y), bfhi(z0.y), bflo(z0.z), bfhi(z0.z), bflo(z0.w), bfhi(z0.w), bflo(z1.x), bfhi(z1.x), bflo(z1.y), bfhi(z1.y), bflo(z1.z), bfhi(z1.z), bflo(z1.w), bfhi(z1.w)};
          const float* gn = INP(I_GNG) + l * 128 + c0;
#pragma unroll
          for (int j = 0; j < 16; ++j) o[j] = o[j] * rn * gn[j] * silu_f(z[j]);
          v4u w0, w1; w0.x = pk2(o[0], o[1]); w0.y = pk2(o[2], o[3]); w0.z = pk2(o[4], o[5]); w0.w = pk2(o[6], o[7]); w1.x = pk2(o[8], o[9]); w1.y = pk2(o[10], o[11]); w1.z = pk2(o[12], o[13]); w1.w = pk2(o[14], o[15]);
          bf16* mp = (bf16*)(F.ws + WS_MIX) + row * 1024 + h * 128 + c0;
          *(v4u*)mp = w0; *(v4u*)(mp + 8) = w1; } }
    __syncthreads();
}
__device__ __forceinline__ void gdn_sample_scan(FA, int l, int it) {
    const int tid = F.tid, lane = F.lane, w = F.wave, g = lane >> 4, n = lane & 15;
    const int k = it - 1024, s_ = k >> 2, h = k & 3;
    __builtin_amdgcn_fence(__ATOMIC_ACQUIRE, "agent"); asm volatile("s_waitcnt vmcnt(0)" ::: "memory"); __syncthreads();
    const float* S0 = INP(I_SGDN) + ((size_t)(l * 16 + s_) * 4 + h) * 16384;
    f32x4 S[8];
#pragma unroll
    for (int t = 0; t < 8; ++t)
#pragma unroll
        for (int r = 0; r < 4; ++r) S[t][r] = S0[(size_t)(16 * t + 4 * g + r) * 128 + 16 * w + n];
    ScanStage st; sc_load(F, A, st, it, tid, w, lane); sc_store(F, A, st, 0, tid);
    __syncthreads();
    sc_chunk(F, A, S, st.U0n, st.gln, 0, it, w, lane);
    float* Sout = F.out + O_SSG + ((size_t)(l * 16 + s_) * 4 + h) * 16384;
#pragma unroll
    for (int t = 0; t < 8; ++t)
#pragma unroll
        for (int r = 0; r < 4; ++r) Sout[(size_t)(16 * t + 4 * g + r) * 128 + 16 * w + n] = S[t][r];
    asm volatile("s_waitcnt vmcnt(0)" ::: "memory"); __syncthreads();
}
__device__ __forceinline__ int gdn_item_of(int j) { return j < 1024 ? ((((j >> 2) & 1) * 128 + (j >> 3)) * 4 + (j & 3)) : j; }
constexpr int SW_KL = 0, SW_VT = 27648;
__device__ __forceinline__ void swa_item(FA, int l, int item) {
    const int tid = F.tid, lane = F.lane, w = F.wave, g = lane >> 4, n = lane & 15;
    const bool samp = item >= 512;
    const int hk = item & 1, sb = samp ? ((item - 512) >> 1) : (item >> 8), c = samp ? 0 : ((item >> 1) & 127);
    const int c0 = (c >= 2) ? c - 2 : 0;
    const int nkeys = samp ? 144 : (c - c0 + 1) * 64, nkp = (nkeys + 31) & ~31;
    const int krow0 = samp ? (MP + sb * 16 - 128) : (sb * SEQ + c0 * 64);
    const bf16* PROJ = (const bf16*)(F.ws + WS_BIG);
    LAS bf16* KL = (LAS bf16*)(F.lds + SW_KL); LAS bf16* VT = (LAS bf16*)(F.lds + SW_VT);
    const float* gk = INP(I_SKG) + l * 64;
    for (int idx = tid; idx < nkp * 8; idx += NWAVES * 64) {
        const int key = idx >> 3, ch = idx & 7;
        float kv[8], vv[8];
        if (key >= nkeys) {
#pragma unroll
            for (int j = 0; j < 8; ++j) { kv[j] = 0.f; vv[j] = 0.f; }
        } else if (samp && key < 128) {
            const float* kp = INP(I_CSK) + ((size_t)(l * 16 + sb) * 128 + key) * 128 + hk * 64 + ch * 8; const float* vp = INP(I_CSV) + ((size_t)(l * 16 + sb) * 128 + key) * 128 + hk * 64 + ch * 8;
            const f32x4 k0 = *(const f32x4*)kp, k1 = *(const f32x4*)(kp + 4), v0 = *(const f32x4*)vp, v1 = *(const f32x4*)(vp + 4);
#pragma unroll
            for (int j = 0; j < 4; ++j) { kv[j] = k0[j]; kv[4 + j] = k1[j]; vv[j] = v0[j]; vv[4 + j] = v1[j]; }
        } else {
            const size_t row = (size_t)(krow0 + key);
            const v4u kb = *(const v4u*)(PROJ + row * NPROJ + PC_SK + hk * 64 + ch * 8), vb = *(const v4u*)(PROJ + row * NPROJ + PC_SV + hk * 64 + ch * 8);
            kv[0] = bflo(kb.x); kv[1] = bfhi(kb.x); kv[2] = bflo(kb.y); kv[3] = bfhi(kb.y); kv[4] = bflo(kb.z); kv[5] = bfhi(kb.z); kv[6] = bflo(kb.w); kv[7] = bfhi(kb.w);
            vv[0] = bflo(vb.x); vv[1] = bfhi(vb.x); vv[2] = bflo(vb.y); vv[3] = bfhi(vb.y); vv[4] = bflo(vb.z); vv[5] = bfhi(vb.z); vv[6] = bflo(vb.w); vv[7] = bfhi(vb.w);
            float s = 0.f;
#pragma unroll
            for (int j = 0; j < 8; ++j) s += kv[j] * kv[j];
            s = xadd<1>(s); s = xadd<2>(s); s = xadd<4>(s);
            const float r = __builtin_amdgcn_rsqf(s * (1.0f / 64.0f) + EPS);
#pragma unroll
            for (int j = 0; j < 8; ++j) kv[j] = kv[j] * r * gk[ch * 8 + j];
            float* ok = nullptr; float* ov = nullptr;
            if (samp) { const size_t o = ((size_t)(l * 16 + sb) * 16 + (key - 128)) * 128 + hk * 64 + ch * 8; ok = F.out + O_SSK + o; ov = F.out + O_SSV + o; }
            else if (c >= 126 && key >= (c - c0) * 64) { const int t = c * 64 + (key - (c - c0) * 64) - (SEQ - 128);
                const size_t o = ((size_t)(l * 2 + sb) * 128 + t) * 128 + hk * 64 + ch * 8; ok = F.out + O_PSK + o; ov = F.out + O_PSV + o; }
            if (ok) { *(f32x4*)ok = (f32x4){kv[0], kv[1], kv[2], kv[3]}; *(f32x4*)(ok + 4) = (f32x4){kv[4], kv[5], kv[6], kv[7]};
                      *(f32x4*)ov = (f32x4){vv[0], vv[1], vv[2], vv[3]}; *(f32x4*)(ov + 4) = (f32x4){vv[4], vv[5], vv[6], vv[7]}; }
        }
        v4u kw; kw.x = pk2(kv[0], kv[1]); kw.y = pk2(kv[2], kv[3]); kw.z = pk2(kv[4], kv[5]); kw.w = pk2(kv[6], kv[7]);
        *(LAS v4u*)(KL + key * 72 + ch * 8) = kw;
#pragma unroll
        for (int j = 0; j < 8; ++j) VT[(ch * 8 + j) * 200 + key] = f2bf(vv[j]);
    }
    __syncthreads();
    const bool active = samp ? (w < 2) : true;
    if (active) {
        const int head = hk * 2 + (samp ? w : (w >> 2)), tok0 = samp ? 0 : 16 * (w & 3);
        const size_t qrow = (size_t)(samp ? (MP + sb * 16) : (sb * SEQ + c * 64)) + tok0 + n;
        const float* gq = INP(I_SQG) + l * 64;
        float q[16];
#pragma unroll
        for (int s = 0; s < 2; ++s) { const v4u qb = *(const v4u*)(PROJ + qrow * NPROJ + PC_SQ + head * 64 + 32 * s + 8 * g);
            q[8 * s + 0] = bflo(qb.x); q[8 * s + 1] = bfhi(qb.x); q[8 * s + 2] = bflo(qb.y); q[8 * s + 3] = bfhi(qb.y); q[8 * s + 4] = bflo(qb.z); q[8 * s + 5] = bfhi(qb.z); q[8 * s + 6] = bflo(qb.w); q[8 * s + 7] = bfhi(qb.w); }
        float ss = 0.f;
#pragma unroll
        for (int j = 0; j < 16; ++j) ss += q[j] * q[j];
        ss = xadd<16>(ss); ss = xadd32(ss);
        const float sc = (1.0f / sqrtf(ss * (1.0f / 64.0f) + EPS)) * 0.125f;
        bf16x8 qf[2];
#pragma unroll
        for (int s = 0; s < 2; ++s) { float t[8];
#pragma unroll
            for (int j = 0; j < 8; ++j) t[j] = q[8 * s + j] * sc * gq[32 * s + 8 * g + j];
            qf[s] = mk8(pk2(t[0], t[1]), pk2(t[2], t[3]), pk2(t[4], t[5]), pk2(t[6], t[7])); }
        const float sink = INP(I_SINK)[l * 4 + head];
        f32x4 st[12]; float mx = sink;
#pragma unroll
        for (int t = 0; t < 12; ++t) {
            if (16 * t < nkp) { f32x4 a = (f32x4){0.f, 0.f, 0.f, 0.f};
#pragma unroll
                for (int s = 0; s < 2; ++s) a = mfma16(*(const LAS bf16x8*)(KL + (16 * t + n) * 72 + 32 * s + 8 * g), qf[s], a);
#pragma unroll
                for (int r = 0; r < 4; ++r) if (16 * t + 4 * g + r >= nkeys) a[r] = -1e30f;
                st[t] = a; }
            else st[t] = (f32x4){-1e30f, -1e30f, -1e30f, -1e30f};
#pragma unroll
            for (int r = 0; r < 4; ++r) mx = fmaxf(mx, st[t][r]);
        }
        mx = xmax<16>(mx); mx = xmax32(mx);
        float sum = 0.f;
#pragma unroll
        for (int t = 0; t < 12; ++t)
#pragma unroll
            for (int r = 0; r < 4; ++r) { const float p = __expf(st[t][r] - mx); st[t][r] = p; sum += p; }
        sum = xadd<16>(sum); sum = xadd32(sum);
        const float inv = 1.0f / (sum + __expf(sink - mx));
        bf16x8 Pb[6];
#pragma unroll
        for (int k = 0; k < 6; ++k) Pb[k] = mk8(pk2(st[2 * k][0], st[2 * k][1]), pk2(st[2 * k][2], st[2 * k][3]), pk2(st[2 * k + 1][0], st[2 * k + 1][1]), pk2(st[2 * k + 1][2], st[2 * k + 1][3]));
        bf16* MIX = (bf16*)(F.ws + WS_MIX);
#pragma unroll
        for (int th = 0; th < 4; ++th) { f32x4 a = (f32x4){0.f, 0.f, 0.f, 0.f};
#pragma unroll
            for (int k = 0; k < 6; ++k) if (32 * k < nkp) { const LAS bf16* p = VT + (16 * th + n) * 200 + 32 * k + 4 * g; const v2u a0 = *(const LAS v2u*)p, a1 = *(const LAS v2u*)(p + 16);
                a = mfma16(mk8(a0.x, a0.y, a1.x, a1.y), Pb[k], a); }
            v2u o; o.x = pk2(a[0] * inv, a[1] * inv); o.y = pk2(a[2] * inv, a[3] * inv);
            *(v2u*)(MIX + qrow * 1024 + 512 + head * 64 + 16 * th + 4 * g) = o; }
    }
    __syncthreads();
}
__device__ __forceinline__ void sc_row(FA, int l, int row) {
    const int lane = F.lane, c = 4 * lane;
    const bool samp = row >= MP; const int t = samp ? ((row - MP) & 15) : (row & (SEQ - 1)), sb = samp ? ((row - MP) >> 4) : (row >> 13);
    const bf16* PROJ = (const bf16*)(F.ws + WS_BIG);
    float p[3][4];
#pragma unroll
    for (int d = 0; d < 3; ++d) { const int tt = t - 2 + d;
        if (tt >= 0) { const bf16* pr = PROJ + (size_t)(row - 2 + d) * NPROJ; const v2u a = *(const v2u*)(pr + PC_SCC + c), b = *(const v2u*)(pr + PC_SCH + c);
            p[d][0] = bflo(a.x) * bflo(b.x); p[d][1] = bfhi(a.x) * bfhi(b.x); p[d][2] = bflo(a.y) * bflo(b.y); p[d][3] = bfhi(a.y) * bfhi(b.y); }
        else if (samp) { const f32x4 v = *(const f32x4*)(INP(I_SSC) + ((size_t)(l * 16 + sb) * 2 + (tt + 2)) * 256 + c); p[d][0] = v[0]; p[d][1] = v[1]; p[d][2] = v[2]; p[d][3] = v[3]; }
        else { p[d][0] = 0.f; p[d][1] = 0.f; p[d][2] = 0.f; p[d][3] = 0.f; } }
    const float* wsc = INP(I_WSC) + (size_t)l * 3 * 256 + c;
    const f32x4 w0 = *(const f32x4*)wsc, w1 = *(const f32x4*)(wsc + 256), w2 = *(const f32x4*)(wsc + 512);
    const v2u bb = *(const v2u*)(PROJ + (size_t)row * NPROJ + PC_SCB + c);
    const float scb[4] = {bflo(bb.x), bfhi(bb.x), bflo(bb.y), bfhi(bb.y)};
    float o[4];
#pragma unroll
    for (int j = 0; j < 4; ++j) o[j] = scb[j] * ((w0[j] * p[0][j] + w1[j] * p[1][j]) + w2[j] * p[2][j]);
    v2u ow; ow.x = pk2(o[0], o[1]); ow.y = pk2(o[2], o[3]);
    *(v2u*)((bf16*)(F.ws + WS_MIX) + (size_t)row * 1024 + 768 + c) = ow;
    const int tl = samp ? 14 : SEQ - 2;
    if (t >= tl) { float* dst = samp ? F.out + O_SSC + ((size_t)(l * 16 + sb) * 2 + (t - tl)) * 256 + c : F.out + O_PSC + ((size_t)(l * 2 + sb) * 2 + (t - tl)) * 256 + c;
        *(f32x4*)dst = (f32x4){p[2][0], p[2][1], p[2][2], p[2][3]}; }
}
__device__ __forceinline__ void xattn_prompt_item(FA, int l, int pm, int h) {
    const int tid = F.tid, lane = F.lane, w = F.wave, g = lane >> 4, n = lane & 15;
    const int b = pm >> 5;
    const bf16* K = (const bf16*)(F.ws + WS_MEMK) + ((size_t)l * 512 + b * 256) * 1024 + h * 256;
    const bf16* VT = (const bf16*)(F.ws + WS_MEMVT) + (size_t)((l * 2 + b) * 4 + h) * 65536;
    const bf16* QA = (const bf16*)(F.ws + WS_QATT);
    { v4u kr[8];
#pragma unroll
      for (int hb = 0; hb < 2; ++hb) {
#pragma unroll
        for (int i = 0; i < 8; ++i) { const int idx = tid + 512 * (8 * hb + i), key = idx >> 5, ch = idx & 31; kr[i] = *(const v4u*)(K + (size_t)key * 1024 + ch * 8); }
#pragma unroll
        for (int i = 0; i < 8; ++i) { const int idx = tid + 512 * (8 * hb + i), key = idx >> 5, ch = idx & 31; *(LAS v4u*)(F.lds + key * 528 + ch * 16) = kr[i]; } } }
    const size_t row0 = (size_t)pm * 256 + w * 32 + n;
    const float* gq = INP(I_MQG) + l * 256;
    bf16x8 q0[8], q1[8];
    { const f32x4 a0 = *(const f32x4*)((const float*)(F.ws + WS_QSS) + row0 * 16 + h * 4), a1 = *(const f32x4*)((const float*)(F.ws + WS_QSS) + (row0 + 16) * 16 + h * 4);
      const float r0 = (1.0f / sqrtf(((a0[0] + a0[1]) + (a0[2] + a0[3])) * (1.0f / 256.0f) + EPS)) * 0.0625f, r1 = (1.0f / sqrtf(((a1[0] + a1[1]) + (a1[2] + a1[3])) * (1.0f / 256.0f) + EPS)) * 0.0625f;
#pragma unroll
      for (int s = 0; s < 8; ++s) { const float* gg = gq + 32 * s + 8 * g;
          const v4u x = *(const v4u*)(QA + row0 * 1024 + h * 256 + 32 * s + 8 * g), y = *(const v4u*)(QA + (row0 + 16) * 1024 + h * 256 + 32 * s + 8 * g);
          q0[s] = mk8(pk2(bflo(x.x) * r0 * gg[0], bfhi(x.x) * r0 * gg[1]), pk2(bflo(x.y) * r0 * gg[2], bfhi(x.y) * r0 * gg[3]), pk2(bflo(x.z) * r0 * gg[4], bfhi(x.z) * r0 * gg[5]), pk2(bflo(x.w) * r0 * gg[6], bfhi(x.w) * r0 * gg[7]));
          q1[s] = mk8(pk2(bflo(y.x) * r1 * gg[0], bfhi(y.x) * r1 * gg[1]), pk2(bflo(y.y) * r1 * gg[2], bfhi(y.y) * r1 * gg[3]), pk2(bflo(y.z) * r1 * gg[4], bfhi(y.z) * r1 * gg[5]), pk2(bflo(y.w) * r1 * gg[6], bfhi(y.w) * r1 * gg[7])); } }
    __syncthreads();
    bf16x8 P0[8], P1[8]; float inv0, inv1;
    { f32x4 st0[16], st1[16];
      const LAS unsigned char* kb = F.lds + n * 528 + g * 16;
#pragma unroll
      for (int t = 0; t < 16; ++t) { f32x4 a0 = (f32x4){0.f, 0.f, 0.f, 0.f}, a1 = (f32x4){0.f, 0.f, 0.f, 0.f};
#pragma unroll
          for (int s = 0; s < 8; ++s) { const bf16x8 a = *(const LAS bf16x8*)(kb + t * (16 * 528) + s * 64); a0 = mfma16(a, q0[s], a0); a1 = mfma16(a, q1[s], a1); }
          st0[t] = a0; st1[t] = a1; }
      float m0 = -1e30f, m1 = -1e30f;
#pragma unroll
      for (int t = 0; t < 16; ++t)
#pragma unroll
          for (int r = 0; r < 4; ++r) { m0 = fmaxf(m0, st0[t][r]); m1 = fmaxf(m1, st1[t][r]); }
      m0 = xmax<16>(m0); m0 = xmax32(m0); m1 = xmax<16>(m1); m1 = xmax32(m1);
      float s0 = 0.f, s1 = 0.f;
#pragma unroll
      for (int t = 0; t < 16; ++t)
#pragma unroll
          for (int r = 0; r < 4; ++r) { const float p0 = __expf(st0[t][r] - m0), p1 = __expf(st1[t][r] - m1); st0[t][r] = p0; st1[t][r] = p1; s0 += p0; s1 += p1; }
      s0 = xadd<16>(s0); s0 = xadd32(s0); s1 = xadd<16>(s1); s1 = xadd32(s1);
      inv0 = 1.0f / s0; inv1 = 1.0f / s1;
#pragma unroll
      for (int k = 0; k < 8; ++k) { P0[k] = mk8(pk2(st0[2 * k][0], st0[2 * k][1]), pk2(st0[2 * k][2], st0[2 * k][3]), pk2(st0[2 * k + 1][0], st0[2 * k + 1][1]), pk2(st0[2 * k + 1][2], st0[2 * k + 1][3]));
                                    P1[k] = mk8(pk2(st1[2 * k][0], st1[2 * k][1]), pk2(st1[2 * k][2], st1[2 * k][3]), pk2(st1[2 * k + 1][0], st1[2 * k + 1][1]), pk2(st1[2 * k + 1][2], st1[2 * k + 1][3])); } }
    { v4u vr[8];
#pragma unroll
      for (int i = 0; i < 8; ++i) { const int idx = tid + 512 * i, hd = idx >> 5, ch = idx & 31; vr[i] = *(const v4u*)(VT + (size_t)hd * 256 + ch * 8); }
      __syncthreads();
#pragma unroll
      for (int i = 0; i < 8; ++i) { const int idx = tid + 512 * i, hd = idx >> 5, ch = idx & 31; *(LAS v4u*)(F.lds + hd * 528 + ch * 16) = vr[i]; }
#pragma unroll
      for (int i = 8; i < 16; ++i) { const int idx = tid + 512 * i, hd = idx >> 5, ch = idx & 31; vr[i - 8] = *(const v4u*)(VT + (size_t)hd * 256 + ch * 8); }
#pragma unroll
      for (int i = 8; i < 16; ++i) { const int idx = tid + 512 * i, hd = idx >> 5, ch = idx & 31; *(LAS v4u*)(F.lds + hd * 528 + ch * 16) = vr[i - 8]; } }
    __syncthreads();
    { const LAS unsigned char* vb = F.lds + n * 528 + g * 16;
      bf16* o0p = (bf16*)(F.ws + WS_ATT) + row0 * 1024 + h * 256 + 4 * g; bf16* o1p = o0p + 16 * 1024;
#pragma unroll 4
      for (int th = 0; th < 16; ++th) { f32x4 a0 = (f32x4){0.f, 0.f, 0.f, 0.f}, a1 = (f32x4){0.f, 0.f, 0.f, 0.f};
#pragma unroll
          for (int k = 0; k < 8; ++k) { const bf16x8 a = *(const LAS bf16x8*)(vb + th * (16 * 528) + k * 64); a0 = mfma16(a, P0[k], a0); a1 = mfma16(a, P1[k], a1); }
          v2u o; o.x = pk2(a0[0] * inv0, a0[1] * inv0); o.y = pk2(a0[2] * inv0, a0[3] * inv0); *(v2u*)(o0p + 16 * th) = o;
          o.x = pk2(a1[0] * inv1, a1[1] * inv1); o.y = pk2(a1[2] * inv1, a1[3] * inv1); *(v2u*)(o1p + 16 * th) = o; } }
    __syncthreads();
}
constexpr int XS_RED = 0, XS_SUM = 512, XS_PL = 1024;
__device__ __forceinline__ void xattn_sample_item(FA, int l, int item) {
    const int lane = F.lane, w = F.wave, g = lane >> 4, n = lane & 15;
    const int s_ = item >> 2, h = item & 3;
    const float* Kc = INP(I_CMK) + ((size_t)(l * 16 + s_) * 256) * 1024 + h * 256;
    const float* Vc = INP(I_CMV) + ((size_t)(l * 16 + s_) * 256) * 1024 + h * 256;
    LAS float* RED = (LAS float*)(F.lds + XS_RED); LAS float* SUM = (LAS float*)(F.lds + XS_SUM); LAS bf16* PL = (LAS bf16*)(F.lds + XS_PL);
    bf16* QA = (bf16*)(F.ws + WS_QATT);
    const size_t row = (size_t)MP + s_ * 16 + n;
    const f32x4 qs = *(const f32x4*)((const float*)(F.ws + WS_QSS) + row * 16 + h * 4);
    const float rq = (1.0f / sqrtf(((qs[0] + qs[1]) + (qs[2] + qs[3])) * (1.0f / 256.0f) + EPS)) * 0.0625f;
    const float* gq = INP(I_MQG) + l * 256;
    bf16x8 qf[8];
#pragma unroll
    for (int s = 0; s < 8; ++s) { const v4u qb = *(const v4u*)(QA + row * 1024 + h * 256 + 32 * s + 8 * g); const float* gg = gq + 32 * s + 8 * g;
        qf[s] = mk8(pk2(bflo(qb.x) * rq * gg[0], bfhi(qb.x) * rq * gg[1]), pk2(bflo(qb.y) * rq * gg[2], bfhi(qb.y) * rq * gg[3]),
                    pk2(bflo(qb.z) * rq * gg[4], bfhi(qb.z) * rq * gg[5]), pk2(bflo(qb.w) * rq * gg[6], bfhi(qb.w) * rq * gg[7])); }
    f32x4 st[2]; float mx = -1e30f;
#pragma unroll
    for (int t = 0; t < 2; ++t) { f32x4 a = (f32x4){0.f, 0.f, 0.f, 0.f};
#pragma unroll
        for (int s = 0; s < 8; ++s) { const float* kp = Kc + (size_t)(32 * w + 16 * t + n) * 1024 + 32 * s + 8 * g; const f32x4 k0 = *(const f32x4*)kp, k1 = *(const f32x4*)(kp + 4);
            a = mfma16(mk8(pk2(k0[0], k0[1]), pk2(k0[2], k0[3]), pk2(k1[0], k1[1]), pk2(k1[2], k1[3])), qf[s], a); }
        st[t] = a;
#pragma unroll
        for (int r = 0; r < 4; ++r) mx = fmaxf(mx, a[r]); }
    mx = xmax<16>(mx); mx = xmax32(mx);
    if (g == 0) RED[w * 16 + n] = mx;
    __syncthreads();
    float gm = RED[n];
#pragma unroll
    for (int j = 1; j < 8; ++j) gm = fmaxf(gm, RED[j * 16 + n]);
    float sum = 0.f;
#pragma unroll
    for (int t = 0; t < 2; ++t) {
#pragma unroll
        for (int r = 0; r < 4; ++r) { const float p = __expf(st[t][r] - gm); st[t][r] = p; sum += p; }
        v2u pw; pw.x = pk2(st[t][0], st[t][1]); pw.y = pk2(st[t][2], st[t][3]);
        *(LAS v2u*)(PL + n * 264 + 32 * w + 16 * t + 4 * g) = pw; }
    sum = xadd<16>(sum); sum = xadd32(sum);
    if (g == 0) SUM[w * 16 + n] = sum;
    __syncthreads();
    float tot = 0.f;
#pragma unroll
    for (int j = 0; j < 8; ++j) tot += SUM[j * 16 + n];
    const float inv = 1.0f / tot;
#pragma unroll
    for (int th = 0; th < 2; ++th) { f32x4 a = (f32x4){0.f, 0.f, 0.f, 0.f};
#pragma unroll
        for (int k = 0; k < 8; ++k) { const float* vp = Vc + (size_t)(32 * k + 8 * g) * 1024 + 32 * w + 16 * th + n;
            const bf16x8 av = mk8(pk2(vp[0], vp[1024]), pk2(vp[2048], vp[3072]), pk2(vp[4096], vp[5120]), pk2(vp[6144], vp[7168]));
            a = mfma16(av, *(const LAS bf16x8*)(PL + n * 264 + 32 * k + 8 * g), a); }
        v2u o; o.x = pk2(a[0] * inv, a[1] * inv); o.y = pk2(a[2] * inv, a[3] * inv);
        *(v2u*)((bf16*)(F.ws + WS_ATT) + row * 1024 + h * 256 + 32 * w + 16 * th + 4 * g) = o; }
    __syncthreads();
}
__device__ __forceinline__ void cg_unpack(const v4u a, float (&o)[8]) { o[0] = bflo(a.x); o[1] = bfhi(a.x); o[2] = bflo(a.y); o[3] = bfhi(a.y); o[4] = bflo(a.z); o[5] = bfhi(a.z); o[6] = bflo(a.w); o[7] = bfhi(a.w); }
template <int NROWS> __device__ __forceinline__ void convgate_task(FA, int l, int run, int chk) {
    const int j0 = chk * 8, row0 = run * 16;
    const bool samp = row0 >= MP; const int sb = (row0 - MP) >> 4;
    const bf16* U = (const bf16*)(F.ws + WS_BIG);
    const float* wf = INP(I_WFC) + (size_t)l * 3 * NUP;
    float wg[3][8], wv[3][8];
#pragma unroll
    for (int d = 0; d < 3; ++d) { const f32x4 a0 = *(const f32x4*)(wf + d * NUP + j0), a1 = *(const f32x4*)(wf + d * NUP + j0 + 4), b0 = *(const f32x4*)(wf + d * NUP + DFF + j0), b1 = *(const f32x4*)(wf + d * NUP + DFF + j0 + 4);
#pragma unroll
        for (int j = 0; j < 4; ++j) { wg[d][j] = a0[j]; wg[d][4 + j] = a1[j]; wv[d][j] = b0[j]; wv[d][4 + j] = b1[j]; } }
    float g2[8], g1[8], v2[8], v1[8];
    if (samp) { const float* st = INP(I_SFFN) + ((size_t)(l * 16 + sb) * 2) * NUP + j0;
#pragma unroll
        for (int j = 0; j < 8; ++j) { g2[j] = st[j]; v2[j] = st[DFF + j]; g1[j] = st[NUP + j]; v1[j] = st[NUP + DFF + j]; } }
    else if ((row0 & (SEQ - 1)) == 0) {
#pragma unroll
        for (int j = 0; j < 8; ++j) { g2[j] = 0.f; g1[j] = 0.f; v2[j] = 0.f; v1[j] = 0.f; } }
    else { const bf16* p2 = U + (size_t)(row0 - 2) * NUP + j0; cg_unpack(*(const v4u*)p2, g2); cg_unpack(*(const v4u*)(p2 + DFF), v2); cg_unpack(*(const v4u*)(p2 + NUP), g1); cg_unpack(*(const v4u*)(p2 + NUP + DFF), v1); }
    const bf16* pu = launder_g(U + (size_t)row0 * NUP + j0);
    bf16* pg = launder_g((bf16*)(F.ws + WS_GREG) + (size_t)row0 * DFF + j0);
#pragma unroll 2
    for (int r = 0; r < NROWS; ++r) {
        float g0[8], v0[8]; cg_unpack(*(const v4u*)pu, g0); cg_unpack(*(const v4u*)(pu + DFF), v0);
        float o[8];
#pragma unroll
        for (int j = 0; j < 8; ++j) { const float yg = (wg[0][j] * g2[j] + wg[1][j] * g1[j]) + wg[2][j] * g0[j], yv = (wv[0][j] * v2[j] + wv[1][j] * v1[j]) + wv[2][j] * v0[j]; o[j] = silu_f(yg) * yv;
            g2[j] = g1[j]; g1[j] = g0[j]; v2[j] = v1[j]; v1[j] = v0[j]; }
        v4u ow; ow.x = pk2(o[0], o[1]); ow.y = pk2(o[2], o[3]); ow.z = pk2(o[4], o[5]); ow.w = pk2(o[6], o[7]);
        *(v4u*)pg = ow;
        pu += NUP; pg += DFF;
    }
}
template <int MODE> __device__ __forceinline__ void skinny_item(FA, const bf16* Asmp, const bf16* Bt, int K, int item, const float* Xs, float* Yo) {
    const int lane = F.lane, w = F.wave, g = lane >> 4, n = lane & 15;
    const int mg = item >> 4, nt = item & 15, j = w & 3, kh = w >> 2, Ks = K >> 3, ns = Ks >> 5;
    const bf16* ap = Asmp + (size_t)(mg * 16 + n) * K + w * Ks + 8 * g;
    const bf16* bp = Bt + (size_t)(nt * 64 + n) * K + w * Ks + 8 * g;
    const size_t bs = (size_t)16 * K;
    float pre[4] = {0.f, 0.f, 0.f, 0.f};
    if (kh == 0) {
#pragma unroll
        for (int r = 0; r < 4; ++r) { const size_t row = (size_t)MP + mg * 16 + 4 * g + r; const size_t o = row * 1024 + nt * 64 + 16 * j + n;
            if (MODE == 0) pre[r] = Xs ? Xs[o - (size_t)MP * 1024] : bf2f(((const bf16*)(F.ws + WS_HB))[o]);
            else pre[r] = pg8::row_scale16((const float*)(F.ws + WS_SS), (int)row, 1.0f / 1024.0f); } }
    f32x4 cc[4];
#pragma unroll
    for (int t = 0; t < 4; ++t) cc[t] = (f32x4){0.f, 0.f, 0.f, 0.f};
    for (int s0 = 0; s0 < ns; s0 += 6) {
        bf16x8 a[6], b[6][4];
#pragma unroll
        for (int u = 0; u < 6; ++u) if (s0 + u < ns) { a[u] = *(const bf16x8*)(ap + (s0 + u) * 32);
#pragma unroll
            for (int t = 0; t < 4; ++t) b[u][t] = *(const bf16x8*)(bp + t * bs + (s0 + u) * 32); }
#pragma unroll
        for (int u = 0; u < 6; ++u) if (s0 + u < ns) {
#pragma unroll
            for (int t = 0; t < 4; ++t) cc[t] = mfma16(a[u], b[u][t], cc[t]); }
    }
    LAS f32x4* RED = (LAS f32x4*)F.lds;
    LAS float* PART = (LAS float*)(F.lds + 32768);
#pragma unroll
    for (int t = 0; t < 4; ++t) RED[(w * 4 + t) * 64 + lane] = cc[t];
    __syncthreads();
    float* SS = (float*)(F.ws + WS_SS);
    if (kh == 0) {
        f32x4 c = RED[j * 64 + lane];
#pragma unroll
        for (int sl = 1; sl < 8; ++sl) c = c + RED[(sl * 4 + j) * 64 + lane];
#pragma unroll
        for (int r = 0; r < 4; ++r) {
            const int lr = 4 * g + r; const size_t row = (size_t)MP + mg * 16 + lr; const size_t o = row * 1024 + nt * 64 + 16 * j + n;
            float q;
            if (MODE == 0) {
                bf16* HB = (bf16*)(F.ws + WS_HB);
                const float h0 = pre[r] + c[r];
                HB[o] = f2bf(h0); if (Yo) Yo[o] = h0;
                q = h0 * h0;
            } else {
                const float v0 = c[r] * pre[r]; ((bf16*)(F.ws + WS_QATT))[o] = f2bf(v0);
                q = v0 * v0;
            }
            q = xadd<1>(q); q = xadd<2>(q); q = xadd<4>(q); q = xadd<8>(q);
            if (n == 0) PART[lr * 4 + j] = q;
        }
    }
    __syncthreads();
    if (F.tid < 16) { const size_t row = (size_t)MP + mg * 16 + F.tid; float* dst = (MODE == 0) ? SS : (float*)(F.ws + WS_QSS);
        dst[row * 16 + nt] = (PART[F.tid * 4] + PART[F.tid * 4 + 1]) + (PART[F.tid * 4 + 2] + PART[F.tid * 4 + 3]); }
    __syncthreads();
}
constexpr int PH_PER_LAYER = 9, N_PHASES = 1 + DEPTH * PH_PER_LAYER;
#ifndef GDN_REP_PREP
#define GDN_REP_PREP 1
#endif
#ifndef GDN_REP_SCAN
#define GDN_REP_SCAN 1
#endif
#ifndef GDN_REP_O
#define GDN_REP_O 1
#endif
#ifndef GDN_REP_MID
#define GDN_REP_MID 1
#endif
#ifndef GDN_SPLIT_P
#define GDN_SPLIT_P 0
#endif
#ifndef GDN_SPLIT_O
#define GDN_SPLIT_O 0
#endif
#ifndef REP_MASK
#define REP_MASK 0
#endif
#ifndef REP_N
#define REP_N 2
#endif
#ifndef MIX_MASK
#define MIX_MASK 127
#endif
#ifndef PH_MASK
#define PH_MASK 1023
#endif
#ifndef MK_ONE_LAUNCH
#define MK_ONE_LAUNCH 1
#endif
#define LAUNDER_FRAME() do { unsigned long long w_ = (unsigned long long)A.ws, o_ = (unsigned long long)A.out, k_ = (unsigned long long)__builtin_amdgcn_kernarg_segment_ptr(); int t_ = threadIdx.x, b_ = blockIdx.x, g_ = gridDim.x; \
        asm volatile("" : "+s"(w_), "+s"(o_), "+s"(k_), "+s"(b_), "+s"(g_), "+v"(t_)); F.kp = (const CAS char*)k_; F.ws = (unsigned char*)(GAS unsigned char*)w_; F.out = (float*)(GAS float*)o_; \
        F.tid = t_; F.lane = t_ & 63; F.wave = __builtin_amdgcn_readfirstlane(t_ >> 6); F.bid = b_; F.G = g_; F.ctl = (unsigned*)(F.ws + WS_CTL); } while (0)
__global__ void __launch_bounds__(NWAVES * 64, 2) fwd(Args A) {
    extern __shared__ __attribute__((aligned(16))) unsigned char lds[];
    Frame F;
    F.lds = (LAS unsigned char*)lds;
    F.MISC = (volatile LAS unsigned*)(F.lds + MISC_OFF);
    F.tid = threadIdx.x; F.lane = F.tid & 63; F.wave = __builtin_amdgcn_readfirstlane(F.tid >> 6);
    F.G = gridDim.x; F.bid = blockIdx.x;
    F.out = A.out; F.ws = A.ws; F.ctl = (unsigned*)(A.ws + WS_CTL);
    for (int u = F.tid; u < (LDS_BYTES - LDSCTL_OFF) / 4; u += NWAVES * 64) ((LAS unsigned*)(F.lds + LDSCTL_OFF))[u] = 0u;
    __syncthreads();
    XcdBarrier bar; bar.bar = F.ctl + CW_BAR; bar.x = 0; bar.st = nullptr;
    const bool multi = (A.ph_hi - A.ph_lo) > 1;
    if (multi) bar = xcd_barrier_post(F.ctl + CW_BAR, F.MISC + 8);

    for (int ph = A.ph_lo; ph < A.ph_hi; ++ph) {
        if (ph == 0) { LAUNDER_FRAME(); if (PH_MASK & 1) p_prologue(F, A); }
        else {
            const int l = (ph - 1) / PH_PER_LAYER, kind = (ph - 1) % PH_PER_LAYER;
            const int reps = ((REP_MASK >> kind) & 1) ? REP_N : 1;
            for (int rep = 0; rep < reps; ++rep) {
            if (kind == 0 && (PH_MASK & 2)) {
                LAUNDER_FRAME(); bf16* HB = (bf16*)(F.ws + WS_HB); float* SS = (float*)(F.ws + WS_SS); unsigned char* wb = wbuf(F, l); const int gw = F.bid * NWAVES + F.wave, NGW = F.G * NWAVES; (void)HB; (void)SS; (void)wb; (void)gw; (void)NGW;
                pg8::Gemm gm{HB, (const bf16*)(wb + WB_WIN), M, NPROJ, 1024}; pg8::StaticOrder S; S.init(M, NPROJ, F.G, F.bid);
                pg8::EpiProj E{(bf16*)(F.ws + WS_BIG), NPROJ, SS, (float*)(F.ws + WS_AB), PC_AB / 256};
                pg8::gemm_phase<pg8::EpiProj, pg8::StaticOrder, true, true>(F.lds + RING_OFF, gm, S, E);
                if (l == 0) {
                    pg8::Gemm g2{(const bf16*)(F.ws + WS_MB), (const bf16*)(F.ws + WS_WMKV), 512, 8192, 1024}; pg8::StaticOrder S2; S2.init(512, 8192, F.G, F.G - 1 - F.bid);
                    pg8::EpiMemKV E2{F.out + O_PMK, F.out + O_PMV, (const float*)(F.ws + WS_RM), (float*)(F.ws + WS_KSS)};
                    pg8::gemm_phase<pg8::EpiMemKV, pg8::StaticOrder, true, true>(F.lds + RING_OFF, g2, S2, E2);
                }
            } else if (kind == 1 && (PH_MASK & 4)) {
                LAUNDER_FRAME(); bf16* HB = (bf16*)(F.ws + WS_HB); float* SS = (float*)(F.ws + WS_SS); unsigned char* wb = wbuf(F, l); const int gw = F.bid * NWAVES + F.wave, NGW = F.G * NWAVES; (void)HB; (void)SS; (void)wb; (void)gw; (void)NGW;
#define GDN_IDS() LAUNDER_FRAME(); const bool isscan = F.bid < 16; const int wi = F.bid - 16, NW = F.G - 16, gww = wi * NWAVES + F.wave, NGWW = NW * NWAVES; (void)isscan; (void)wi; (void)NW; (void)gww; (void)NGWW
                { GDN_IDS(); if (isscan) gdn_scan_prompt(F, A, l, F.bid, l * 2 + rep); }
                { GDN_IDS();
                  if (!isscan) { unsigned* pend = nullptr;
                    for (int j = wi; j < NITEM; j += NW) { const int it = gdn_item_of(j); const bool smp = j >= 1024; const int fl_ = l * 2 + rep;
                        gdn_prep_item(F, A, l, it, pend);
                        pend = smp ? nullptr : F.ctl + CW_READY + fl_ * 1024 + (((j >> 2) & 1) * 4 + (j & 3)) * 128 + (j >> 3); }
                    asm volatile("s_waitcnt vmcnt(0)" ::: "memory"); __syncthreads();
                    if (pend && F.tid == 0) __hip_atomic_store(pend, 1u, __ATOMIC_RELAXED, __HIP_MEMORY_SCOPE_AGENT); } }
                { GDN_IDS(); if (!isscan) for (int j = wi; j < NITEM; j += NW) if (j >= 1024) { gdn_sample_scan(F, A, l, j);
                        if (F.tid == 0) __hip_atomic_store(F.ctl + CW_SDONE + (l * 2 + rep) * 64 + (j - 1024), 1u, __ATOMIC_RELAXED, __HIP_MEMORY_SCOPE_AGENT); } }
                { const int fl = l * 2 + rep, Q1 = 0, Q2 = Q1 + 544, Q3 = Q2 + 260, Q4 = Q3 + ((l == 0 && rep == 0) ? 32 : 0), Q5 = Q4 + NITEM;
                  for (;;) {
                    LAUNDER_FRAME();
                    volatile LAS unsigned* qslot = F.MISC + 16;
                    if (F.tid == 0) *qslot = __hip_atomic_fetch_add(F.ctl + CW_QH + fl * 64, 1u, __ATOMIC_RELAXED, __HIP_MEMORY_SCOPE_AGENT);
                    __syncthreads();
                    const int q = __builtin_amdgcn_readfirstlane((int)*qslot);
                    __syncthreads();
                    if (q >= Q5) break;
                    if (q < Q2) swa_item(F, A, l, q - Q1);
                    else if (q < Q3) { const int r0 = (q - Q2) * 64 + F.wave;
#pragma unroll
                        for (int r = 0; r < 8; ++r) sc_row(F, A, l, r0 + 8 * r); }
                    else if (q < Q4) { const int r0 = (q - Q3) * 64 + F.wave; for (int r = 0; r < 8; ++r) memkv_fix_row(F, A, r0 + 8 * r); }
                    else { const int j = q - Q4, it = gdn_item_of(j); const bool smp = j >= 1024; const int c = j >> 3, b = (j >> 2) & 1, h = j & 3;
                        OPre opre; gdn_o_pre(F, A, it, smp ? MP + ((j - 1024) >> 2) * 16 : b * SEQ + c * 64, smp ? 16 : 64, h, opre);
                        if (F.wave == 0) {
                            unsigned spins = 0;
                            if (!smp) { const unsigned* prog = F.ctl + CW_PROG + ((fl * 8 + b * 4 + h) * 2) * 64;
                                while ((unsigned)__builtin_amdgcn_readfirstlane(__hip_atomic_load(prog, __ATOMIC_RELAXED, __HIP_MEMORY_SCOPE_AGENT)) < (unsigned)(c + 1) ||
                                       (unsigned)__builtin_amdgcn_readfirstlane(__hip_atomic_load(prog + 64, __ATOMIC_RELAXED, __HIP_MEMORY_SCOPE_AGENT)) < (unsigned)(c + 1)) { __builtin_amdgcn_s_sleep(8); if (++spins > (1u << 20)) break; } }
                            else { const unsigned* sd = F.ctl + CW_SDONE + fl * 64 + (j - 1024);
                                while ((unsigned)__builtin_amdgcn_readfirstlane(__hip_atomic_load(sd, __ATOMIC_RELAXED, __HIP_MEMORY_SCOPE_AGENT)) == 0u) { __builtin_amdgcn_s_sleep(8); if (++spins > (1u << 20)) break; } }
                            __builtin_amdgcn_fence(__ATOMIC_ACQUIRE, "agent"); asm volatile("s_waitcnt vmcnt(0)" ::: "memory"); }
                        __syncthreads();
                        gdn_o_item(F, A, l, it, smp ? MP + ((j - 1024) >> 2) * 16 : b * SEQ + c * 64, smp ? 16 : 64, h, opre); }
                  } }
            } else if ((kind == 2 || kind == 5 || kind == 8) && (PH_MASK & 32)) {
                LAUNDER_FRAME(); bf16* HB = (bf16*)(F.ws + WS_HB); float* SS = (float*)(F.ws + WS_SS); unsigned char* wb = wbuf(F, l); const int gw = F.bid * NWAVES + F.wave, NGW = F.G * NWAVES; (void)HB; (void)SS; (void)wb; (void)gw; (void)NGW;
                const bf16* Ain = (kind == 2) ? (const bf16*)(F.ws + WS_MIX) : (kind == 5) ? (const bf16*)(F.ws + WS_ATT) : (const bf16*)(F.ws + WS_GREG);
                const bf16* Bt = (const bf16*)(wb + ((kind == 2) ? WB_WO : (kind == 5) ? WB_WMO : WB_WDN));
                const int Kd = (kind == 8) ? DFF : 1024;
                pg8::Gemm gm{Ain, Bt, MP, 1024, Kd}; pg8::StaticOrder S; S.init(MP, 1024, F.G, F.bid);
                pg8::EpiResid E{(l == 0 && kind == 2) ? INP(I_XP) : nullptr, HB, (l == DEPTH - 1 && kind == 8) ? F.out : nullptr, SS};
                pg8::gemm_phase<pg8::EpiResid, pg8::StaticOrder, true, true>(F.lds + RING_OFF, gm, S, E);
                for (int it = F.G - 1 - F.bid; it < 256; it += F.G) skinny_item<0>(F, A, Ain + (size_t)MP * Kd, Bt, Kd, it, (l == 0 && kind == 2) ? INP(I_XS) : nullptr, (l == DEPTH - 1 && kind == 8) ? F.out : nullptr);
            } else if (kind == 3 && (PH_MASK & 64)) {
                LAUNDER_FRAME(); bf16* HB = (bf16*)(F.ws + WS_HB); float* SS = (float*)(F.ws + WS_SS); unsigned char* wb = wbuf(F, l); const int gw = F.bid * NWAVES + F.wave, NGW = F.G * NWAVES; (void)HB; (void)SS; (void)wb; (void)gw; (void)NGW;
                pg8::Gemm gm{HB, (const bf16*)(wb + WB_WMQ), MP, 1024, 1024}; pg8::StaticOrder S; S.init(MP, 1024, F.G, F.bid);
                pg8::EpiQ E{(bf16*)(F.ws + WS_QATT), SS, (float*)(F.ws + WS_QSS)};
                pg8::gemm_phase<pg8::EpiQ, pg8::StaticOrder, true, true>(F.lds + RING_OFF, gm, S, E);
                for (int it = F.G - 1 - F.bid; it < 256; it += F.G) skinny_item<1>(F, A, HB + (size_t)MP * 1024, (const bf16*)(wb + WB_WMQ), 1024, it, nullptr, nullptr);
            } else if (kind == 4 && (PH_MASK & 128)) {
                LAUNDER_FRAME(); bf16* HB = (bf16*)(F.ws + WS_HB); float* SS = (float*)(F.ws + WS_SS); unsigned char* wb = wbuf(F, l); const int gw = F.bid * NWAVES + F.wave, NGW = F.G * NWAVES; (void)HB; (void)SS; (void)wb; (void)gw; (void)NGW;
                { const int fl = l * 2 + rep, NCT = (l + 1 < DEPTH) ? (CI_LAYER + 31) / 32 : 0, Q1 = 64, Q2 = Q1 + 256, Q3 = Q2 + NCT;
                  for (;;) {
                    LAUNDER_FRAME();
                    volatile LAS unsigned* qslot = F.MISC + 16;
                    if (F.tid == 0) *qslot = __hip_atomic_fetch_add(F.ctl + CW_QH + (8 + fl) * 64, 1u, __ATOMIC_RELAXED, __HIP_MEMORY_SCOPE_AGENT);
                    __syncthreads();
                    const int q = __builtin_amdgcn_readfirstlane((int)*qslot);
                    __syncthreads();
                    if (q >= Q3) break;
                    if (q < Q1) xattn_sample_item(F, A, l, q);
                    else if (q < Q2) { const int it = q - Q1; xattn_prompt_item(F, A, l, it >> 2, it & 3); }
                    else { LAS float* scr = (LAS float*)(F.lds + RING_OFF + F.wave * 16384); const int base = (q - Q2) * 32 + F.wave * 4;
                           for (int k = 0; k < 4; ++k) if (base + k < CI_LAYER) conv_layer_item(F, A, l + 1, base + k, scr);
                           __syncthreads(); }
                  } }
            } else if (kind == 6 && (PH_MASK & 256)) {
                LAUNDER_FRAME(); bf16* HB = (bf16*)(F.ws + WS_HB); float* SS = (float*)(F.ws + WS_SS); unsigned char* wb = wbuf(F, l); const int gw = F.bid * NWAVES + F.wave, NGW = F.G * NWAVES; (void)HB; (void)SS; (void)wb; (void)gw; (void)NGW;
                pg8::Gemm gm{HB, (const bf16*)(wb + WB_WUP), M, NUP, 1024}; pg8::StaticOrder S; S.init(M, NUP, F.G, F.bid);
                pg8::EpiUp E{(bf16*)(F.ws + WS_GREG), (bf16*)(F.ws + WS_BIG), SS, INP(I_WFC) + (size_t)l * 3 * NUP, F.out + O_PFC + (size_t)l * 2 * 2 * NUP, F.out + O_SFC + (size_t)l * 16 * 2 * NUP};
                pg8::gemm_phase<pg8::EpiUp, pg8::StaticOrder, true, true>(F.lds + RING_OFF, gm, S, E);
            } else if (kind == 7 && (PH_MASK & 512)) {
                LAUNDER_FRAME(); bf16* HB = (bf16*)(F.ws + WS_HB); float* SS = (float*)(F.ws + WS_SS); unsigned char* wb = wbuf(F, l); const int gw = F.bid * NWAVES + F.wave, NGW = F.G * NWAVES; (void)HB; (void)SS; (void)wb; (void)gw; (void)NGW;
                const int NG = MP / 64 + MS / 16;
                const int NT = NG * (DFF / 8), gt = F.bid * (NWAVES * 64) + F.tid, GT = F.G * NWAVES * 64;
                for (int t = gt; t < NT; t += GT) { const int gi = t / (DFF / 8), chk = t - gi * (DFF / 8); const int run = (gi < MP / 64) ? gi * 4 : (MP / 16 + (gi - MP / 64)); convgate_task<2>(F, A, l, run, chk); }
            }
            }
        }
        if (ph + 1 < A.ph_hi) xcd_barrier(bar);
    }
}

extern "C" void kernel_launch(void* const* d_in, const int* in_sizes, int n_in, void* d_out, int out_size, void* d_ws, size_t ws_size, hipStream_t stream) {
    static int grid = 0;
    if (grid == 0) {
        if (n_in != N_IN || in_sizes[0] != MP * DM || (size_t)out_size != O_END || ws_size < WS_END) {
            fprintf(stderr, "kernel_launch: unexpected shapes: n_in %d in0 %d out %d ws %zu (need %zu); nothing launched\n", n_in, n_in > 0 ? in_sizes[0] : -1, out_size, ws_size, (size_t)WS_END); grid = -1; return; }
        int dev = 0, cus = 0, per_cu = 0;
        if (hipGetDevice(&dev) != hipSuccess || hipDeviceGetAttribute(&cus, hipDeviceAttributeMultiprocessorCount, dev) != hipSuccess) { grid = -1; return; }
        if (hipFuncSetAttribute((const void*)fwd, hipFuncAttributeMaxDynamicSharedMemorySize, LDS_BYTES) != hipSuccess) { fprintf(stderr, "kernel_launch: hipFuncSetAttribute failed\n"); grid = -1; return; }
        if (hipOccupancyMaxActiveBlocksPerMultiprocessor(&per_cu, (const void*)fwd, NWAVES * 64, LDS_BYTES) != hipSuccess || per_cu < 1) fprintf(stderr, "kernel_launch: occupancy query says %d\n", per_cu);
        (void)hipGetLastError();
        grid = cus;
    }
    if (grid < 0) return;
    (void)hipMemsetAsync((char*)d_ws + WS_CTL, 0, CTL_ZERO_BYTES, stream);
    Args a{};
    for (int i = 0; i < N_IN; ++i) a.in[i] = (const float*)d_in[i];
    a.out = (float*)d_out; a.ws = (unsigned char*)d_ws;
#if MK_ONE_LAUNCH
    a.ph_lo = 0; a.ph_hi = N_PHASES;
    hipLaunchKernelGGL(fwd, dim3(grid), dim3(NWAVES * 64), LDS_BYTES, stream, a);
#else
    for (int ph = 0; ph < N_PHASES; ++ph) { a.ph_lo = ph; a.ph_hi = ph + 1; hipLaunchKernelGGL(fwd, dim3(grid), dim3(NWAVES * 64), LDS_BYTES, stream, a); }
#endif
}
```

Baseline: 3.670 ms.

## Rebalance phases, drop redundant stores, prefetch xattn operands, fix grid at 256

Several unrelated changes are bundled. Stores that are never consumed are skipped: bf16 HB is not written when the fp32 Y output is, and the projection column tile that only feeds AB is not written to O. The cross-attention prompt item becomes a static per-workgroup mapping that issues its K loads before the phase barrier settles, and the sample item prefetches K and V into registers. The next layer's conv-prep work is split so that the non-window part moves into the GDN output queue, and the scan waves raise their scheduling priority. The grid is pinned to 256 workgroups, which adds register pressure and refuses to launch on devices with fewer CUs.

```diff
diff --git a/kernel.hip b/kernel.hip
--- a/kernel.hip
+++ b/kernel.hip
@@ -66,7 +66,7 @@
 #pragma unroll
                 for (int bj = 0; bj < 2; ++bj) { const f32x4 v0 = acc[ai][bj][m][0] * rs, v1 = acc[ai][bj][m][1] * rs;
                     u32x4 w; w.x = cvt_pk_bf16(v0[0], v0[1]); w.y = cvt_pk_bf16(v0[2], v0[3]); w.z = cvt_pk_bf16(v1[0], v1[1]); w.w = cvt_pk_bf16(v1[2], v1[3]);
-                    *(u32x4*)(rowp + bj * HALF) = w;
+                    if (u.pn != ab_pn) *(u32x4*)(rowp + bj * HALF) = w;
                     if (bj == 0 && abt) { *(f32x4*)(AB + (size_t)row * 8) = v0; *(f32x4*)(AB + (size_t)row * 8 + 4) = v1; } }
                 if (m & 1) asm volatile("" ::: "memory"); }
     }
@@ -87,11 +87,11 @@
                         h0 = (f32x4){__uint_as_float(p.x << 16), __uint_as_float(p.x & 0xffff0000u), __uint_as_float(p.y << 16), __uint_as_float(p.y & 0xffff0000u)};
                         h1 = (f32x4){__uint_as_float(p.z << 16), __uint_as_float(p.z & 0xffff0000u), __uint_as_float(p.w << 16), __uint_as_float(p.w & 0xffff0000u)}; }
                     h0 = h0 + acc[ai][bj][m][0]; h1 = h1 + acc[ai][bj][m][1];
-                    u32x4 w; w.x = cvt_pk_bf16(h0[0], h0[1]); w.y = cvt_pk_bf16(h0[2], h0[3]); w.z = cvt_pk_bf16(h1[0], h1[1]); w.w = cvt_pk_bf16(h1[2], h1[3]); *(u32x4*)(HB + o) = w;
-                    if (Y) { *(f32x4*)(Y + o) = h0; *(f32x4*)(Y + o + 4) = h1; }
+                    u32x4 w; w.x = cvt_pk_bf16(h0[0], h0[1]); w.y = cvt_pk_bf16(h0[2], h0[3]); w.z = cvt_pk_bf16(h1[0], h1[1]); w.w = cvt_pk_bf16(h1[2], h1[3]);
+                    if (Y) { *(f32x4*)(Y + o) = h0; *(f32x4*)(Y + o + 4) = h1; } else *(u32x4*)(HB + o) = w;
                     q += ((h0[0] * h0[0] + h0[1] * h0[1]) + (h0[2] * h0[2] + h0[3] * h0[3])) + ((h1[0] * h1[0] + h1[1] * h1[1]) + (h1[2] * h1[2] + h1[3] * h1[3])); }
                 q = xadd<16>(q); q = xadd32(q);
-                if (fq == 0) ss[(size_t)row * 16 + u.pn * 4 + wc] = q;
+                if (fq == 0 && !Y) ss[(size_t)row * 16 + u.pn * 4 + wc] = q;
                 if (m == 3) asm volatile("" ::: "memory"); }
     }
 };
@@ -118,7 +118,7 @@
 };
 struct EpiUp {
     static constexpr bool PERM = true, AFTER_DRAIN = false;
-    bf16_t* G; bf16_t* U; const float* ss; const float* wf; float* pst; float* sst;
+    bf16_t* G; bf16_t* U; const float* ss; const float* wf; float* outp; int lyr;
     __device__ __forceinline__ void operator()(const f32x4 (&acc)[2][2][4][2], const Unit& u, int wr, int wc, int fr, int fq) const {
         const int row0 = u.pm * BM + wr * 64 + fr, c = u.pn * HALF + wc * 32 + 8 * fq;
         float wg[3][8], wv[3][8];
@@ -141,8 +141,9 @@
                     u32x4 w; w.x = cvt_pk_bf16(ug[0], ug[1]); w.y = cvt_pk_bf16(ug[2], ug[3]); w.z = cvt_pk_bf16(ug[4], ug[5]); w.w = cvt_pk_bf16(ug[6], ug[7]); *(u32x4*)up = w;
                     w.x = cvt_pk_bf16(uv[0], uv[1]); w.y = cvt_pk_bf16(uv[2], uv[3]); w.z = cvt_pk_bf16(uv[4], uv[5]); w.w = cvt_pk_bf16(uv[6], uv[7]); *(u32x4*)(up + 2816) = w;
                     float* st = nullptr;
-                    if (fr >= 14) { if (u.pm == 64) st = sst + ((size_t)((row - 16384) >> 4) * 2 + (fr - 14)) * 5632 + c;
-                                    else if ((row & 8191) >= 8190) st = pst + ((size_t)(row >> 13) * 2 + (fr - 14)) * 5632 + c; }
+                    int ly_ = lyr; unsigned long long ob_ = (unsigned long long)outp; asm volatile("" : "+s"(ly_), "+s"(ob_)); float* op_ = (float*)ob_;
+                    if (fr >= 14) { if (u.pm == 64) st = op_ + (size_t)26935296 + (size_t)ly_ * (16 * 2 * 5632) + ((size_t)((row - 16384) >> 4) * 2 + (fr - 14)) * 5632 + c;
+                                    else if ((row & 8191) >= 8190) st = op_ + (size_t)22061056 + (size_t)ly_ * (2 * 2 * 5632) + ((size_t)(row >> 13) * 2 + (fr - 14)) * 5632 + c; }
                     if (st) { *(f32x4*)st = (f32x4){ug[0], ug[1], ug[2], ug[3]}; *(f32x4*)(st + 4) = (f32x4){ug[4], ug[5], ug[6], ug[7]};
                               *(f32x4*)(st + 2816) = (f32x4){uv[0], uv[1], uv[2], uv[3]}; *(f32x4*)(st + 2820) = (f32x4){uv[4], uv[5], uv[6], uv[7]}; } }
                 float o[8];
@@ -307,7 +308,7 @@
 constexpr float EPS = 1e-6f;
 enum { I_XP = 0, I_XS, I_MEM, I_SGDN, I_SGCONV, I_CSK, I_CSV, I_SSC, I_CMK, I_CMV, I_SFFN, I_NMIX, I_WIN, I_WGCONV, I_ALOG, I_DTB, I_GNG, I_SQG, I_SKG, I_SINK,
        I_WSC, I_WO, I_NMEM, I_NMIN, I_WMQ, I_WMK, I_WMV, I_MQG, I_MKG, I_WMO, I_NFFN, I_WUP, I_WFC, I_WDN, N_IN };
-constexpr size_t O_Y = 0, O_PSG = 17039360, O_PGC = 17563648, O_PSK = 17600512, O_PSV = 17731584, O_PSC = 17862656, O_PMK = 17866752, O_PMV = 19963904, O_PFC = 22061056,
+static_assert(true, ""); constexpr size_t O_Y = 0, O_PSG = 17039360, O_PGC = 17563648, O_PSK = 17600512, O_PSV = 17731584, O_PSC = 17862656, O_PMK = 17866752, O_PMV = 19963904, O_PFC = 22061056,
                  O_SSG = 22151168, O_SGC = 26345472, O_SSK = 26640384, O_SSV = 26771456, O_SSC = 26902528, O_SFC = 26935296, O_END = 27656192;
 
 constexpr size_t MiB = 1u << 20;
@@ -483,9 +484,9 @@
 __device__ __forceinline__ void p_prologue(FA) {
     LAS float* scr = (LAS float*)(F.lds + RING_OFF + F.wave * 16384);
     const int gw = F.bid * NWAVES + F.wave, NGW = F.G * NWAVES;
-    for (int it = gw; it < CI_LAYER + 8 * CI_SQ; it += NGW) {
-        if (it < CI_LAYER) { conv_layer_item(F, A, 0, it, scr); continue; }
-        const int r = it - CI_LAYER, mat = r / CI_SQ, item = r - mat * CI_SQ, l = mat >> 1;
+    for (int it = gw; it < CI_WIN + 8 * CI_SQ; it += NGW) {
+        if (it < CI_WIN) { conv_layer_item(F, A, 0, it, scr); continue; }
+        const int r = it - CI_WIN, mat = r / CI_SQ, item = r - mat * CI_SQ, l = mat >> 1;
         const float* W = ((mat & 1) ? INP(I_WMV) : INP(I_WMK)) + (size_t)l * 1024 * 1024;
         conv_item(W, 1024, 1024, (bf16*)(F.ws + WS_WMKV) + (size_t)mat * 1024 * 1024, INP(I_NMIN) + l * 1024, 0, 32, scr, item, F.lane);
     }
@@ -786,12 +787,13 @@
     f32x4 S[8];
 #pragma unroll
     for (int t = 0; t < 8; ++t) S[t] = (f32x4){0.f, 0.f, 0.f, 0.f};
+    if (cw) __builtin_amdgcn_s_setprio(2);
     if (wv == 0) sc_wait_ready(ready, 9, lane);
     __syncthreads();
     ScanStage s0, s1, s2;
     v2u U0c[4]; float gl;
 #define SC_ISSUE(K, ST) do { const int k_ = (K); if (k_ < 128) { \
-        if ((k_ & 7) == 1 && k_ > 1) { if (wv == 0) sc_wait_ready(ready + k_, (128 - k_) < 8 ? (128 - k_) : 8, lane); __syncthreads(); } \
+        if ((k_ & 7) == 1 && k_ > 1) { if (wv == 4) sc_wait_ready(ready + k_, (128 - k_) < 8 ? (128 - k_) : 8, lane); __syncthreads(); }     \
         sc_load(F, A, ST, it0 + k_ * 4, tid, w, lane); } } while (0)
 #define SC_STEP(C, ST) do { const int c_ = (C); if (c_ < 128) { \
         if (cw) sc_chunk(F, A, S, U0c, gl, c_ & 1, it0 + c_ * 4, w, lane); \
@@ -807,6 +809,7 @@
     for (int c = 0; c < 128; c += 3) { SC_STEP(c, s1); SC_STEP(c + 1, s2); SC_STEP(c + 2, s0); }
 #undef SC_ISSUE
 #undef SC_STEP
+    __builtin_amdgcn_s_setprio(0);
     asm volatile("s_waitcnt vmcnt(0)" ::: "memory");
     __syncthreads();
     if (tid == 0) __hip_atomic_store(prog, 128u, __ATOMIC_RELAXED, __HIP_MEMORY_SCOPE_AGENT);
@@ -819,13 +822,7 @@
     }
 }
 constexpr int OI_QG = 0, OI_QK = 17408, OI_OT = 26624;
-struct OPre { v4u z0, z1; };
-__device__ __forceinline__ void gdn_o_pre(FA, int it, int row0, int ntok, int h, OPre& P) {
-    const int tid = F.tid; const int r3 = tid >> 3, c3 = tid & 7;
-    P.z0 = (v4u){0u, 0u, 0u, 0u}; P.z1 = (v4u){0u, 0u, 0u, 0u};
-    if (r3 < ntok) { const bf16* zp = (const bf16*)(F.ws + WS_BIG) + ((size_t)row0 + r3) * NPROJ + PC_Z + h * 128 + c3 * 16; P.z0 = *(const v4u*)zp; P.z1 = *(const v4u*)(zp + 8); }
-}
-__device__ __forceinline__ void gdn_o_item(FA, int l, int it, int row0, int ntok, int h, const OPre& P) {
+__device__ __forceinline__ void gdn_o_item(FA, int l, int it, int row0, int ntok, int h) {
     const int tid = F.tid, lane = F.lane, w = F.wave, g = lane >> 4, n = lane & 15;
     { const int r4 = tid >> 4, c4 = tid & 15, r3 = tid >> 3, c3 = tid & 7;
       const bf16* qg_ = (const bf16*)(F.ws + WS_QG) + (size_t)it * 8192; const bf16* qk_ = (const bf16*)(F.ws + WS_QKM) + (size_t)it * 4096;
@@ -867,7 +864,8 @@
       if (r < ntok) {
           const float rn = __builtin_amdgcn_rsqf(ss * (1.0f / 128.0f) + EPS);
           const size_t row = (size_t)row0 + r;
-          const v4u z0 = P.z0, z1 = P.z1;
+          const bf16* zp = (const bf16*)(F.ws + WS_BIG) + row * NPROJ + PC_Z + h * 128 + c0;
+          const v4u z0 = *(const v4u*)zp, z1 = *(const v4u*)(zp + 8);
           const float z[16] = {bflo(z0.x), bfhi(z0.x), bflo(z0.y), bfhi(z0.y), bflo(z0.z), bfhi(z0.z), bflo(z0.w), bfhi(z0.w), bflo(z1.x), bfhi(z1.x), bflo(z1.y), bfhi(z1.y), bflo(z1.z), bfhi(z1.z), bflo(z1.w), bfhi(z1.w)};
           const float* gn = INP(I_GNG) + l * 128 + c0;
 #pragma unroll
@@ -1025,19 +1023,21 @@
     if (t >= tl) { float* dst = samp ? F.out + O_SSC + ((size_t)(l * 16 + sb) * 2 + (t - tl)) * 256 + c : F.out + O_PSC + ((size_t)(l * 2 + sb) * 2 + (t - tl)) * 256 + c;
         *(f32x4*)dst = (f32x4){p[2][0], p[2][1], p[2][2], p[2][3]}; }
 }
-__device__ __forceinline__ void xattn_prompt_item(FA, int l, int pm, int h) {
+__device__ __forceinline__ void xattn_k_issue(FA, int l, int pm, int h, v4u (&kr)[16]) {
+    const int tid = F.tid, b = pm >> 5;
+    const bf16* K = (const bf16*)(F.ws + WS_MEMK) + ((size_t)l * 512 + b * 256) * 1024 + h * 256;
+#pragma unroll
+    for (int i = 0; i < 16; ++i) { const int idx = tid + 512 * i, key = idx >> 5, ch = idx & 31; kr[i] = *(const v4u*)(K + (size_t)key * 1024 + ch * 8); }
+}
+__device__ __forceinline__ void xattn_prompt_item(FA, int l, int pm, int h, const v4u (&kr)[16]) {
     const int tid = F.tid, lane = F.lane, w = F.wave, g = lane >> 4, n = lane & 15;
     const int b = pm >> 5;
     const bf16* K = (const bf16*)(F.ws + WS_MEMK) + ((size_t)l * 512 + b * 256) * 1024 + h * 256;
     const bf16* VT = (const bf16*)(F.ws + WS_MEMVT) + (size_t)((l * 2 + b) * 4 + h) * 65536;
     const bf16* QA = (const bf16*)(F.ws + WS_QATT);
-    { v4u kr[8];
-#pragma unroll
-      for (int hb = 0; hb < 2; ++hb) {
-#pragma unroll
-        for (int i = 0; i < 8; ++i) { const int idx = tid + 512 * (8 * hb + i), key = idx >> 5, ch = idx & 31; kr[i] = *(const v4u*)(K + (size_t)key * 1024 + ch * 8); }
-#pragma unroll
-        for (int i = 0; i < 8; ++i) { const int idx = tid + 512 * (8 * hb + i), key = idx >> 5, ch = idx & 31; *(LAS v4u*)(F.lds + key * 528 + ch * 16) = kr[i]; } } }
+    {
+#pragma unroll
+      for (int i = 0; i < 16; ++i) { const int idx = tid + 512 * i, key = idx >> 5, ch = idx & 31; *(LAS v4u*)(F.lds + key * 528 + ch * 16) = kr[i]; } }
     const size_t row0 = (size_t)pm * 256 + w * 32 + n;
     const float* gq = INP(I_MQG) + l * 256;
     bf16x8 q0[8], q1[8];
@@ -1073,16 +1073,12 @@
 #pragma unroll
       for (int k = 0; k < 8; ++k) { P0[k] = mk8(pk2(st0[2 * k][0], st0[2 * k][1]), pk2(st0[2 * k][2], st0[2 * k][3]), pk2(st0[2 * k + 1][0], st0[2 * k + 1][1]), pk2(st0[2 * k + 1][2], st0[2 * k + 1][3]));
                                     P1[k] = mk8(pk2(st1[2 * k][0], st1[2 * k][1]), pk2(st1[2 * k][2], st1[2 * k][3]), pk2(st1[2 * k + 1][0], st1[2 * k + 1][1]), pk2(st1[2 * k + 1][2], st1[2 * k + 1][3])); } }
-    { v4u vr[8];
-#pragma unroll
-      for (int i = 0; i < 8; ++i) { const int idx = tid + 512 * i, hd = idx >> 5, ch = idx & 31; vr[i] = *(const v4u*)(VT + (size_t)hd * 256 + ch * 8); }
+    { v4u vr[16];
+#pragma unroll
+      for (int i = 0; i < 16; ++i) { const int idx = tid + 512 * i, hd = idx >> 5, ch = idx & 31; vr[i] = *(const v4u*)(VT + (size_t)hd * 256 + ch * 8); }
       __syncthreads();
 #pragma unroll
-      for (int i = 0; i < 8; ++i) { const int idx = tid + 512 * i, hd = idx >> 5, ch = idx & 31; *(LAS v4u*)(F.lds + hd * 528 + ch * 16) = vr[i]; }
-#pragma unroll
-      for (int i = 8; i < 16; ++i) { const int idx = tid + 512 * i, hd = idx >> 5, ch = idx & 31; vr[i - 8] = *(const v4u*)(VT + (size_t)hd * 256 + ch * 8); }
-#pragma unroll
-      for (int i = 8; i < 16; ++i) { const int idx = tid + 512 * i, hd = idx >> 5, ch = idx & 31; *(LAS v4u*)(F.lds + hd * 528 + ch * 16) = vr[i - 8]; } }
+      for (int i = 0; i < 16; ++i) { const int idx = tid + 512 * i, hd = idx >> 5, ch = idx & 31; *(LAS v4u*)(F.lds + hd * 528 + ch * 16) = vr[i]; } }
     __syncthreads();
     { const LAS unsigned char* vb = F.lds + n * 528 + g * 16;
       bf16* o0p = (bf16*)(F.ws + WS_ATT) + row0 * 1024 + h * 256 + 4 * g; bf16* o1p = o0p + 16 * 1024;
@@ -1102,6 +1098,12 @@
     const float* Vc = INP(I_CMV) + ((size_t)(l * 16 + s_) * 256) * 1024 + h * 256;
     LAS float* RED = (LAS float*)(F.lds + XS_RED); LAS float* SUM = (LAS float*)(F.lds + XS_SUM); LAS bf16* PL = (LAS bf16*)(F.lds + XS_PL);
     bf16* QA = (bf16*)(F.ws + WS_QATT);
+    f32x4 kq[2][8][2];
+#pragma unroll
+    for (int t = 0; t < 2; ++t)
+#pragma unroll
+        for (int s = 0; s < 8; ++s) { const float* kp = Kc + (size_t)(32 * w + 16 * t + n) * 1024 + 32 * s + 8 * g; kq[t][s][0] = *(const f32x4*)kp; kq[t][s][1] = *(const f32x4*)(kp + 4); }
+    __builtin_amdgcn_sched_barrier(0);
     const size_t row = (size_t)MP + s_ * 16 + n;
     const f32x4 qs = *(const f32x4*)((const float*)(F.ws + WS_QSS) + row * 16 + h * 4);
     const float rq = (1.0f / sqrtf(((qs[0] + qs[1]) + (qs[2] + qs[3])) * (1.0f / 256.0f) + EPS)) * 0.0625f;
@@ -1115,11 +1117,18 @@
 #pragma unroll
     for (int t = 0; t < 2; ++t) { f32x4 a = (f32x4){0.f, 0.f, 0.f, 0.f};
 #pragma unroll
-        for (int s = 0; s < 8; ++s) { const float* kp = Kc + (size_t)(32 * w + 16 * t + n) * 1024 + 32 * s + 8 * g; const f32x4 k0 = *(const f32x4*)kp, k1 = *(const f32x4*)(kp + 4);
+        for (int s = 0; s < 8; ++s) { const f32x4 k0 = kq[t][s][0], k1 = kq[t][s][1];
             a = mfma16(mk8(pk2(k0[0], k0[1]), pk2(k0[2], k0[3]), pk2(k1[0], k1[1]), pk2(k1[2], k1[3])), qf[s], a); }
         st[t] = a;
 #pragma unroll
         for (int r = 0; r < 4; ++r) mx = fmaxf(mx, a[r]); }
+    float vq[2][8][8];
+#pragma unroll
+    for (int th = 0; th < 2; ++th)
+#pragma unroll
+        for (int k = 0; k < 8; ++k) { const float* vp = Vc + (size_t)(32 * k + 8 * g) * 1024 + 32 * w + 16 * th + n;
+#pragma unroll
+            for (int j = 0; j < 8; ++j) vq[th][k][j] = vp[(size_t)j * 1024]; }
     mx = xmax<16>(mx); mx = xmax32(mx);
     if (g == 0) RED[w * 16 + n] = mx;
     __syncthreads();
@@ -1143,8 +1152,7 @@
 #pragma unroll
     for (int th = 0; th < 2; ++th) { f32x4 a = (f32x4){0.f, 0.f, 0.f, 0.f};
 #pragma unroll
-        for (int k = 0; k < 8; ++k) { const float* vp = Vc + (size_t)(32 * k + 8 * g) * 1024 + 32 * w + 16 * th + n;
-            const bf16x8 av = mk8(pk2(vp[0], vp[1024]), pk2(vp[2048], vp[3072]), pk2(vp[4096], vp[5120]), pk2(vp[6144], vp[7168]));
+        for (int k = 0; k < 8; ++k) { const bf16x8 av = mk8(pk2(vq[th][k][0], vq[th][k][1]), pk2(vq[th][k][2], vq[th][k][3]), pk2(vq[th][k][4], vq[th][k][5]), pk2(vq[th][k][6], vq[th][k][7]));
             a = mfma16(av, *(const LAS bf16x8*)(PL + n * 264 + 32 * k + 8 * g), a); }
         v2u o; o.x = pk2(a[0] * inv, a[1] * inv); o.y = pk2(a[2] * inv, a[3] * inv);
         *(v2u*)((bf16*)(F.ws + WS_ATT) + row * 1024 + h * 256 + 32 * w + 16 * th + 4 * g) = o; }
@@ -1226,7 +1234,7 @@
             if (MODE == 0) {
                 bf16* HB = (bf16*)(F.ws + WS_HB);
                 const float h0 = pre[r] + c[r];
-                HB[o] = f2bf(h0); if (Yo) Yo[o] = h0;
+                if (Yo) Yo[o] = h0; else HB[o] = f2bf(h0);
                 q = h0 * h0;
             } else {
                 const float v0 = c[r] * pre[r]; ((bf16*)(F.ws + WS_QATT))[o] = f2bf(v0);
@@ -1321,7 +1329,7 @@
                     if (pend && F.tid == 0) __hip_atomic_store(pend, 1u, __ATOMIC_RELAXED, __HIP_MEMORY_SCOPE_AGENT); } }
                 { GDN_IDS(); if (!isscan) for (int j = wi; j < NITEM; j += NW) if (j >= 1024) { gdn_sample_scan(F, A, l, j);
                         if (F.tid == 0) __hip_atomic_store(F.ctl + CW_SDONE + (l * 2 + rep) * 64 + (j - 1024), 1u, __ATOMIC_RELAXED, __HIP_MEMORY_SCOPE_AGENT); } }
-                { const int fl = l * 2 + rep, Q1 = 0, Q2 = Q1 + 544, Q3 = Q2 + 260, Q4 = Q3 + ((l == 0 && rep == 0) ? 32 : 0), Q5 = Q4 + NITEM;
+                { const int fl = l * 2 + rep, Q1 = 0, Q2 = Q1 + 544, Q3 = Q2 + 260, Q3b = Q3 + ((l == 0 && rep == 0) ? 32 : 0), Q4 = Q3b + (CI_LAYER - CI_WIN + 31) / 32, Q5 = Q4 + NITEM;
                   for (;;) {
                     LAUNDER_FRAME();
                     volatile LAS unsigned* qslot = F.MISC + 16;
@@ -1334,9 +1342,11 @@
                     else if (q < Q3) { const int r0 = (q - Q2) * 64 + F.wave;
 #pragma unroll
                         for (int r = 0; r < 8; ++r) sc_row(F, A, l, r0 + 8 * r); }
-                    else if (q < Q4) { const int r0 = (q - Q3) * 64 + F.wave; for (int r = 0; r < 8; ++r) memkv_fix_row(F, A, r0 + 8 * r); }
+                    else if (q < Q3b) { const int r0 = (q - Q3) * 64 + F.wave; for (int r = 0; r < 8; ++r) memkv_fix_row(F, A, r0 + 8 * r); }
+                    else if (q < Q4) { LAS float* scr = (LAS float*)(F.lds + RING_OFF + F.wave * 16384); const int base = (q - Q3b) * 32 + F.wave * 4;
+                           for (int k = 0; k < 4; ++k) if (base + k < CI_LAYER - CI_WIN) conv_layer_item(F, A, l, CI_WIN + base + k, scr);
+                           __syncthreads(); }
                     else { const int j = q - Q4, it = gdn_item_of(j); const bool smp = j >= 1024; const int c = j >> 3, b = (j >> 2) & 1, h = j & 3;
-                        OPre opre; gdn_o_pre(F, A, it, smp ? MP + ((j - 1024) >> 2) * 16 : b * SEQ + c * 64, smp ? 16 : 64, h, opre);
                         if (F.wave == 0) {
                             unsigned spins = 0;
                             if (!smp) { const unsigned* prog = F.ctl + CW_PROG + ((fl * 8 + b * 4 + h) * 2) * 64;
@@ -1346,7 +1356,7 @@
                                 while ((unsigned)__builtin_amdgcn_readfirstlane(__hip_atomic_load(sd, __ATOMIC_RELAXED, __HIP_MEMORY_SCOPE_AGENT)) == 0u) { __builtin_amdgcn_s_sleep(8); if (++spins > (1u << 20)) break; } }
                             __builtin_amdgcn_fence(__ATOMIC_ACQUIRE, "agent"); asm volatile("s_waitcnt vmcnt(0)" ::: "memory"); }
                         __syncthreads();
-                        gdn_o_item(F, A, l, it, smp ? MP + ((j - 1024) >> 2) * 16 : b * SEQ + c * 64, smp ? 16 : 64, h, opre); }
+                        gdn_o_item(F, A, l, it, smp ? MP + ((j - 1024) >> 2) * 16 : b * SEQ + c * 64, smp ? 16 : 64, h); }
                   } }
             } else if ((kind == 2 || kind == 5 || kind == 8) && (PH_MASK & 32)) {
                 LAUNDER_FRAME(); bf16* HB = (bf16*)(F.ws + WS_HB); float* SS = (float*)(F.ws + WS_SS); unsigned char* wb = wbuf(F, l); const int gw = F.bid * NWAVES + F.wave, NGW = F.G * NWAVES; (void)HB; (void)SS; (void)wb; (void)gw; (void)NGW;
@@ -1365,7 +1375,8 @@
                 for (int it = F.G - 1 - F.bid; it < 256; it += F.G) skinny_item<1>(F, A, HB + (size_t)MP * 1024, (const bf16*)(wb + WB_WMQ), 1024, it, nullptr, nullptr);
             } else if (kind == 4 && (PH_MASK & 128)) {
                 LAUNDER_FRAME(); bf16* HB = (bf16*)(F.ws + WS_HB); float* SS = (float*)(F.ws + WS_SS); unsigned char* wb = wbuf(F, l); const int gw = F.bid * NWAVES + F.wave, NGW = F.G * NWAVES; (void)HB; (void)SS; (void)wb; (void)gw; (void)NGW;
-                { const int fl = l * 2 + rep, NCT = (l + 1 < DEPTH) ? (CI_LAYER + 31) / 32 : 0, Q1 = 64, Q2 = Q1 + 256, Q3 = Q2 + NCT;
+                if (F.bid >= F.G - 64) xattn_sample_item(F, A, l, F.bid - (F.G - 64));
+                { const int fl = l * 2 + rep, NCT = (l + 1 < DEPTH) ? (CI_WIN + 31) / 32 : 0, Q1 = 0, Q2 = Q1, Q3 = Q2 + NCT;
                   for (;;) {
                     LAUNDER_FRAME();
                     volatile LAS unsigned* qslot = F.MISC + 16;
@@ -1374,22 +1385,29 @@
                     const int q = __builtin_amdgcn_readfirstlane((int)*qslot);
                     __syncthreads();
                     if (q >= Q3) break;
-                    if (q < Q1) xattn_sample_item(F, A, l, q);
-                    else if (q < Q2) { const int it = q - Q1; xattn_prompt_item(F, A, l, it >> 2, it & 3); }
-                    else { LAS float* scr = (LAS float*)(F.lds + RING_OFF + F.wave * 16384); const int base = (q - Q2) * 32 + F.wave * 4;
-                           for (int k = 0; k < 4; ++k) if (base + k < CI_LAYER) conv_layer_item(F, A, l + 1, base + k, scr);
+                    { LAS float* scr = (LAS float*)(F.lds + RING_OFF + F.wave * 16384); const int base = (q - Q2) * 32 + F.wave * 4;
+                           for (int k = 0; k < 4; ++k) if (base + k < CI_WIN) conv_layer_item(F, A, l + 1, base + k, scr);
                            __syncthreads(); }
                   } }
             } else if (kind == 6 && (PH_MASK & 256)) {
                 LAUNDER_FRAME(); bf16* HB = (bf16*)(F.ws + WS_HB); float* SS = (float*)(F.ws + WS_SS); unsigned char* wb = wbuf(F, l); const int gw = F.bid * NWAVES + F.wave, NGW = F.G * NWAVES; (void)HB; (void)SS; (void)wb; (void)gw; (void)NGW;
                 pg8::Gemm gm{HB, (const bf16*)(wb + WB_WUP), M, NUP, 1024}; pg8::StaticOrder S; S.init(M, NUP, F.G, F.bid);
-                pg8::EpiUp E{(bf16*)(F.ws + WS_GREG), (bf16*)(F.ws + WS_BIG), SS, INP(I_WFC) + (size_t)l * 3 * NUP, F.out + O_PFC + (size_t)l * 2 * 2 * NUP, F.out + O_SFC + (size_t)l * 16 * 2 * NUP};
+                pg8::EpiUp E{(bf16*)(F.ws + WS_GREG), (bf16*)(F.ws + WS_BIG), SS, INP(I_WFC) + (size_t)l * 3 * NUP, F.out, l};
                 pg8::gemm_phase<pg8::EpiUp, pg8::StaticOrder, true, true>(F.lds + RING_OFF, gm, S, E);
             } else if (kind == 7 && (PH_MASK & 512)) {
                 LAUNDER_FRAME(); bf16* HB = (bf16*)(F.ws + WS_HB); float* SS = (float*)(F.ws + WS_SS); unsigned char* wb = wbuf(F, l); const int gw = F.bid * NWAVES + F.wave, NGW = F.G * NWAVES; (void)HB; (void)SS; (void)wb; (void)gw; (void)NGW;
                 const int NG = MP / 64 + MS / 16;
                 const int NT = NG * (DFF / 8), gt = F.bid * (NWAVES * 64) + F.tid, GT = F.G * NWAVES * 64;
                 for (int t = gt; t < NT; t += GT) { const int gi = t / (DFF / 8), chk = t - gi * (DFF / 8); const int run = (gi < MP / 64) ? gi * 4 : (MP / 16 + (gi - MP / 64)); convgate_task<2>(F, A, l, run, chk); }
+            }
+            if (kind == 3 && (PH_MASK & 64)) {
+                LAUNDER_FRAME();
+                const int L = F.bid & 255, wg = (L & 7) * 32 + (L >> 3), pm_ = (wg >> 5) * 8 + (wg & 7), pn_ = (wg & 31) >> 3;
+                v4u kr[16]; xattn_k_issue(F, A, l, pm_, pn_, kr);
+                asm volatile("s_waitcnt vmcnt(0)" ::: "memory"); __syncthreads();
+                if (F.wave == 0) { __builtin_amdgcn_fence(__ATOMIC_ACQUIRE, "agent"); asm volatile("s_waitcnt vmcnt(0)" ::: "memory"); }
+                __syncthreads();
+                xattn_prompt_item(F, A, l, pm_, pn_, kr);
             }
             }
         }
@@ -1407,7 +1425,8 @@
         if (hipFuncSetAttribute((const void*)fwd, hipFuncAttributeMaxDynamicSharedMemorySize, LDS_BYTES) != hipSuccess) { fprintf(stderr, "kernel_launch: hipFuncSetAttribute failed\n"); grid = -1; return; }
         if (hipOccupancyMaxActiveBlocksPerMultiprocessor(&per_cu, (const void*)fwd, NWAVES * 64, LDS_BYTES) != hipSuccess || per_cu < 1) fprintf(stderr, "kernel_launch: occupancy query says %d\n", per_cu);
         (void)hipGetLastError();
-        grid = cus;
+        if (cus < 256) { fprintf(stderr, "kernel_launch: %d CUs, this kernel's tile-to-workgroup maps need 256; nothing launched\n", cus); grid = -1; return; }
+        grid = 256;
     }
     if (grid < 0) return;
     (void)hipMemsetAsync((char*)d_ws + WS_CTL, 0, CTL_ZERO_BYTES, stream);
```

Result: faster. 3.573 ms (median of 2 runs) (-2.6%).
